# Optimization experiments

Hardware: AMD Instinct MI355X
Metric: run time of the kernel (lower is better)

The kernel has to match this reference:

```python
"""Hybrid conditioned decoder trunk: DEPTH post-norm (DeepNorm) residual layers.
Even layers: gated DeltaNet heads || S5 diagonal-SSM channel groups (one combined input
projection, concatenated outputs, one output projection). Odd layers: short gated conv
channels || differential-attention heads with ALiBi (same pattern). Every layer is followed
by a dense SwiGLU FFN. Every sub-layer is adaLN-modulated by a per-sequence vector c.
Inputs: x (BATCH, SEQ, D_MODEL) f32, c (BATCH, D_MODEL) f32, plus parameters.
Output: (BATCH, SEQ, D_MODEL).
"""
import math
import jax, jax.numpy as jnp
from jax import lax


D_MODEL = 2048
BATCH = 4
SEQ = 2048
DEPTH = 4

D_MIX = D_MODEL
N_EVEN = (DEPTH + 1) // 2
N_ODD = DEPTH // 2
A_WIDTH = D_MIX // 2
A_HEAD_DIM = 128
A_HEADS = A_WIDTH // A_HEAD_DIM
A_CONV = 4
CHUNK = 64
B_WIDTH = D_MIX - A_WIDTH
S5_GROUP = 16
S5_GROUPS = B_WIDTH // S5_GROUP
S5_STATE = 64
C_WIDTH = D_MIX // 2
C_CONV = 3
D_WIDTH = D_MIX - C_WIDTH
DA_HEAD_DIM = 128
DA_HEADS = D_WIDTH // (2 * DA_HEAD_DIM)
Q_BLOCK = 128
D_FF = ((8 * D_MODEL // 3 + 255) // 256) * 256
AB_IN = 4 * A_WIDTH + 2 * A_HEADS + B_WIDTH
CD_IN = 3 * C_WIDTH + 3 * D_WIDTH
ALPHA = (2.0 * DEPTH) ** 0.25
BETA = (8.0 * DEPTH) ** -0.25
EPS = 1e-5


def layer_norm(x, g, b):
    xf = x.astype(jnp.float32)
    mu = jnp.mean(xf, axis=-1, keepdims=True)
    var = jnp.mean(jnp.square(xf - mu), axis=-1, keepdims=True)
    return ((xf - mu) * lax.rsqrt(var + EPS) * g + b).astype(x.dtype)


def rms_norm(x, g):
    xf = x.astype(jnp.float32)
    return xf * lax.rsqrt(jnp.mean(jnp.square(xf), axis=-1, keepdims=True) + EPS) * g


def l2_normalize(t):
    return t * lax.rsqrt(jnp.sum(jnp.square(t), axis=-1, keepdims=True) + 1e-6)


def causal_dwconv(x, w):
    K = w.shape[0]
    L = x.shape[1]
    xp = jnp.pad(x, ((0, 0), (K - 1, 0), (0, 0)))
    return sum(w[k] * xp[:, k:k + L] for k in range(K))


def chunk_gated_delta(q, k, v, g, beta):
    Bsz, H, L, dk = q.shape
    dv = v.shape[-1]
    n = L // CHUNK
    q = q.reshape(Bsz, H, n, CHUNK, dk)
    k = k.reshape(Bsz, H, n, CHUNK, dk)
    v = v.reshape(Bsz, H, n, CHUNK, dv)
    g = jnp.cumsum(g.reshape(Bsz, H, n, CHUNK), axis=-1)
    beta = beta.reshape(Bsz, H, n, CHUNK)
    tril = jnp.tril(jnp.ones((CHUNK, CHUNK), dtype=bool))
    strict = jnp.tril(jnp.ones((CHUNK, CHUNK), dtype=bool), k=-1)
    gdiff = g[..., :, None] - g[..., None, :]
    decay = jnp.where(tril, jnp.exp(jnp.where(tril, gdiff, 0.0)), 0.0)
    k_beta = k * beta[..., None]
    v_beta = v * beta[..., None]
    lower = jnp.where(strict, jnp.einsum('bhnid,bhnjd->bhnij', k_beta, k) * decay, 0.0)
    eye = jnp.eye(CHUNK, dtype=jnp.float32)
    T = lax.linalg.triangular_solve(eye + lower, jnp.broadcast_to(eye, lower.shape),
                                    left_side=True, lower=True, unit_diagonal=True)
    u = jnp.einsum('bhnij,bhnjd->bhnid', T, v_beta)
    w = jnp.einsum('bhnij,bhnjd->bhnid', T, k_beta * jnp.exp(g)[..., None])
    intra = jnp.where(tril, jnp.einsum('bhnid,bhnjd->bhnij', q, k) * decay, 0.0)
    q_decay = q * jnp.exp(g)[..., None]
    k_tail = k * jnp.exp(g[..., -1:] - g)[..., None]
    g_last = jnp.exp(g[..., -1])

    def step(S, inp):
        u_n, w_n, qd_n, a_n, kt_n, gl_n = inp
        v_new = u_n - jnp.einsum('bhik,bhkv->bhiv', w_n, S)
        o_n = jnp.einsum('bhik,bhkv->bhiv', qd_n, S) + jnp.einsum('bhij,bhjv->bhiv', a_n, v_new)
        S = S * gl_n[..., None, None] + jnp.einsum('bhik,bhiv->bhkv', kt_n, v_new)
        return S, o_n

    xs = (jnp.moveaxis(u, 2, 0), jnp.moveaxis(w, 2, 0), jnp.moveaxis(q_decay, 2, 0),
          jnp.moveaxis(intra, 2, 0), jnp.moveaxis(k_tail, 2, 0), jnp.moveaxis(g_last, 2, 0))
    S0 = jnp.zeros((Bsz, H, dk, dv), jnp.float32)
    _, o = lax.scan(step, S0, xs)
    return jnp.moveaxis(o, 0, 2).reshape(Bsz, H, L, dv)


def gated_deltanet(q, k, v, z, b, a, conv_w, a_log, dt_bias, norm_g):
    Bsz, L, _ = q.shape
    out_dtype = z.dtype
    qkv = jax.nn.silu(causal_dwconv(jnp.concatenate([q, k, v], axis=-1), conv_w)).astype(jnp.float32)
    q, k, v = jnp.split(qkv, 3, axis=-1)

    def heads(t):
        return t.reshape(Bsz, L, A_HEADS, A_HEAD_DIM).transpose(0, 2, 1, 3)

    q = l2_normalize(heads(q)) * (A_HEAD_DIM ** -0.5)
    k = l2_normalize(heads(k))
    v = heads(v)
    beta = jax.nn.sigmoid(b.astype(jnp.float32)).transpose(0, 2, 1)
    g = (-jnp.exp(a_log.astype(jnp.float32))
         * jax.nn.softplus(a.astype(jnp.float32) + dt_bias.astype(jnp.float32))).transpose(0, 2, 1)
    o = chunk_gated_delta(q, k, v, g, beta).transpose(0, 2, 1, 3)
    zh = z.astype(jnp.float32).reshape(Bsz, L, A_HEADS, A_HEAD_DIM)
    o = rms_norm(o, norm_g) * jax.nn.silu(zh)
    return o.reshape(Bsz, L, A_WIDTH).astype(out_dtype)


def _ssm_combine(left, right):
    a_l, b_l = left
    a_r, b_r = right
    return a_r * a_l, a_r * b_l + b_r


def s5_ssm(u, a_re, a_im, b_re, b_im, c_re, c_im, d, log_dt, w_glu):
    Bsz, L, _ = u.shape
    uf = u.astype(jnp.float32).reshape(Bsz, L, S5_GROUPS, S5_GROUP)
    lam = lax.complex(a_re.astype(jnp.float32), a_im.astype(jnp.float32))
    delta = jnp.exp(log_dt.astype(jnp.float32))[:, None]
    a_bar = jnp.exp(lam * delta)
    b_mat = lax.complex(b_re.astype(jnp.float32), b_im.astype(jnp.float32))
    b_bar = ((a_bar - 1.0) / lam)[:, :, None] * b_mat
    c_mat = lax.complex(c_re.astype(jnp.float32), c_im.astype(jnp.float32))
    bu = jnp.einsum('gpc,blgc->blgp', b_bar, uf.astype(jnp.complex64))
    a_seq = jnp.broadcast_to(a_bar, bu.shape)
    _, states = lax.associative_scan(_ssm_combine, (a_seq, bu), axis=1)
    y = jnp.einsum('gcp,blgp->blgc', c_mat, states).real + d.astype(jnp.float32) * uf
    y = jax.nn.gelu(y).reshape(Bsz, L, B_WIDTH)
    y = y * jax.nn.sigmoid(y @ w_glu.astype(jnp.float32))
    return y.astype(u.dtype)


def diff_attention(q, k, v, lq1, lk1, lq2, lk2, norm_g, lambda_init):
    Bsz, L, _ = q.shape
    out_dtype = v.dtype
    q = q.astype(jnp.float32).reshape(Bsz, L, DA_HEADS, 2, DA_HEAD_DIM).transpose(0, 2, 3, 1, 4)
    k = k.astype(jnp.float32).reshape(Bsz, L, DA_HEADS, 2, DA_HEAD_DIM).transpose(0, 2, 3, 1, 4)
    v = v.astype(jnp.float32).reshape(Bsz, L, DA_HEADS, 2 * DA_HEAD_DIM).transpose(0, 2, 1, 3)
    lam = (jnp.exp(jnp.sum(lq1.astype(jnp.float32) * lk1.astype(jnp.float32)))
           - jnp.exp(jnp.sum(lq2.astype(jnp.float32) * lk2.astype(jnp.float32))) + lambda_init)
    scale = DA_HEAD_DIM ** -0.5
    slopes = 2.0 ** (-8.0 * jnp.arange(1, DA_HEADS + 1, dtype=jnp.float32) / DA_HEADS)
    nb = L // Q_BLOCK
    q_blocks = jnp.moveaxis(q.reshape(Bsz, DA_HEADS, 2, nb, Q_BLOCK, DA_HEAD_DIM), 3, 0)
    kpos = jnp.arange(L)

    def one_block(args):
        qb, bi = args
        qpos = bi * Q_BLOCK + jnp.arange(Q_BLOCK)
        dist = qpos[:, None] - kpos[None, :]
        bias = -slopes[:, None, None] * dist.astype(jnp.float32)
        s = jnp.einsum('bhiqd,bhikd->bhiqk', qb, k) * scale + bias[None, :, None]
        s = jnp.where(dist >= 0, s, -jnp.inf)
        p = jax.nn.softmax(s, axis=-1)
        attn = p[:, :, 0] - lam * p[:, :, 1]
        return jnp.einsum('bhqk,bhkv->bhqv', attn, v)

    o = lax.map(one_block, (q_blocks, jnp.arange(nb)))
    o = jnp.moveaxis(o, 0, 2).reshape(Bsz, DA_HEADS, L, 2 * DA_HEAD_DIM)
    o = rms_norm(o, norm_g) * (1.0 - lambda_init)
    return o.transpose(0, 2, 1, 3).reshape(Bsz, L, D_WIDTH).astype(out_dtype)


def mixer_ab(h, w_in, w_out, conv_w, a_log, dt_bias, norm_g,
             a_re, a_im, b_re, b_im, c_re, c_im, d, log_dt, w_glu):
    proj = h @ w_in
    offs = [A_WIDTH, 2 * A_WIDTH, 3 * A_WIDTH, 4 * A_WIDTH,
            4 * A_WIDTH + A_HEADS, 4 * A_WIDTH + 2 * A_HEADS]
    q, k, v, z, b, a, u = jnp.split(proj, offs, axis=-1)
    ya = gated_deltanet(q, k, v, z, b, a, conv_w, a_log, dt_bias, norm_g)
    yb = s5_ssm(u, a_re, a_im, b_re, b_im, c_re, c_im, d, log_dt, w_glu)
    return jnp.concatenate([ya, yb], axis=-1) @ w_out


def mixer_cd(h, w_in, w_out, conv_w, lq1, lk1, lq2, lk2, norm_g, lambda_init):
    proj = h @ w_in
    offs = [C_WIDTH, 2 * C_WIDTH, 3 * C_WIDTH, 3 * C_WIDTH + D_WIDTH, 3 * C_WIDTH + 2 * D_WIDTH]
    gb, gc, xc, q, k, v = jnp.split(proj, offs, axis=-1)
    yc = gb * causal_dwconv(gc * xc, conv_w)
    yd = diff_attention(q, k, v, lq1, lk1, lq2, lk2, norm_g, lambda_init)
    return jnp.concatenate([yc, yd], axis=-1) @ w_out


def swiglu(h, w_gate, w_up, w_down):
    return (jax.nn.silu(h @ w_gate) * (h @ w_up)) @ w_down


def setup_inputs(seed: int = 0) -> dict:
    key = jax.random.key(seed)
    ks = iter(jax.random.split(key, 48))
    nrm = lambda shape, s: jax.random.normal(next(ks), shape, jnp.float32) * s
    inp = {}
    inp["x"] = nrm((BATCH, SEQ, D_MODEL), 1.0)
    inp["c"] = nrm((BATCH, D_MODEL), 1.0)
    inp["ada_w"] = nrm((DEPTH, D_MODEL, 6 * D_MODEL), 0.1 * D_MODEL ** -0.5)
    inp["ada_b"] = nrm((DEPTH, 6 * D_MODEL), 0.01)
    inp["ln1_g"] = 1.0 + nrm((DEPTH, D_MODEL), 0.02)
    inp["ln1_b"] = nrm((DEPTH, D_MODEL), 0.02)
    inp["ln2_g"] = 1.0 + nrm((DEPTH, D_MODEL), 0.02)
    inp["ln2_b"] = nrm((DEPTH, D_MODEL), 0.02)
    inp["ffn_w_gate"] = nrm((DEPTH, D_MODEL, D_FF), D_MODEL ** -0.5)
    inp["ffn_w_up"] = nrm((DEPTH, D_MODEL, D_FF), D_MODEL ** -0.5)
    inp["ffn_w_down"] = nrm((DEPTH, D_FF, D_MODEL), BETA * D_FF ** -0.5)
    inp["ab_w_in"] = nrm((N_EVEN, D_MODEL, AB_IN), D_MODEL ** -0.5)
    inp["ab_w_out"] = nrm((N_EVEN, D_MIX, D_MODEL), BETA * D_MIX ** -0.5)
    inp["dn_conv_w"] = nrm((N_EVEN, A_CONV, 3 * A_WIDTH), A_CONV ** -0.5)
    inp["dn_a_log"] = jnp.log(jax.random.uniform(next(ks), (N_EVEN, A_HEADS), jnp.float32, 1.0, 16.0))
    dt = jnp.exp(jax.random.uniform(next(ks), (N_EVEN, A_HEADS), jnp.float32,
                                    math.log(1e-3), math.log(1e-1)))
    inp["dn_dt_bias"] = dt + jnp.log(-jnp.expm1(-dt))
    inp["dn_norm_g"] = 1.0 + nrm((N_EVEN, A_HEAD_DIM), 0.02)
    inp["s5_a_re"] = -0.5 + nrm((N_EVEN, S5_GROUPS, S5_STATE), 0.01)
    inp["s5_a_im"] = math.pi * jnp.arange(S5_STATE, dtype=jnp.float32) + nrm((N_EVEN, S5_GROUPS, S5_STATE), 0.01)
    inp["s5_b_re"] = nrm((N_EVEN, S5_GROUPS, S5_STATE, S5_GROUP), (2 * S5_GROUP) ** -0.5)
    inp["s5_b_im"] = nrm((N_EVEN, S5_GROUPS, S5_STATE, S5_GROUP), (2 * S5_GROUP) ** -0.5)
    inp["s5_c_re"] = nrm((N_EVEN, S5_GROUPS, S5_GROUP, S5_STATE), 0.5)
    inp["s5_c_im"] = nrm((N_EVEN, S5_GROUPS, S5_GROUP, S5_STATE), 0.5)
    inp["s5_d"] = nrm((N_EVEN, S5_GROUPS, S5_GROUP), 1.0)
    inp["s5_log_dt"] = jax.random.uniform(next(ks), (N_EVEN, S5_GROUPS), jnp.float32,
                                          math.log(1e-3), math.log(1e-1))
    inp["s5_w_glu"] = nrm((N_EVEN, B_WIDTH, B_WIDTH), B_WIDTH ** -0.5)
    inp["cd_w_in"] = nrm((N_ODD, D_MODEL, CD_IN), D_MODEL ** -0.5)
    inp["cd_w_out"] = nrm((N_ODD, D_MIX, D_MODEL), BETA * D_MIX ** -0.5)
    inp["sc_conv_w"] = nrm((N_ODD, C_CONV, C_WIDTH), C_CONV ** -0.5)
    inp["da_lq1"] = nrm((N_ODD, DA_HEAD_DIM), 0.1)
    inp["da_lk1"] = nrm((N_ODD, DA_HEAD_DIM), 0.1)
    inp["da_lq2"] = nrm((N_ODD, DA_HEAD_DIM), 0.1)
    inp["da_lk2"] = nrm((N_ODD, DA_HEAD_DIM), 0.1)
    inp["da_norm_g"] = 1.0 + nrm((N_ODD, 2 * DA_HEAD_DIM), 0.02)
    return inp


def reference(x, c, ada_w, ada_b, ln1_g, ln1_b, ln2_g, ln2_b, ffn_w_gate, ffn_w_up, ffn_w_down,
              ab_w_in, ab_w_out, dn_conv_w, dn_a_log, dn_dt_bias, dn_norm_g,
              s5_a_re, s5_a_im, s5_b_re, s5_b_im, s5_c_re, s5_c_im, s5_d, s5_log_dt, s5_w_glu,
              cd_w_in, cd_w_out, sc_conv_w, da_lq1, da_lk1, da_lq2, da_lk2, da_norm_g):
    c_act = jax.nn.silu(c)
    for i in range(DEPTH):
        mod = c_act @ ada_w[i] + ada_b[i]
        sh1, sc1, g1, sh2, sc2, g2 = [m[:, None, :] for m in jnp.split(mod, 6, axis=-1)]
        h = x * (1.0 + sc1) + sh1
        j = i // 2
        if i % 2 == 0:
            y = mixer_ab(h, ab_w_in[j], ab_w_out[j], dn_conv_w[j], dn_a_log[j], dn_dt_bias[j],
                         dn_norm_g[j], s5_a_re[j], s5_a_im[j], s5_b_re[j], s5_b_im[j],
                         s5_c_re[j], s5_c_im[j], s5_d[j], s5_log_dt[j], s5_w_glu[j])
        else:
            lambda_init = 0.8 - 0.6 * math.exp(-0.3 * i)
            y = mixer_cd(h, cd_w_in[j], cd_w_out[j], sc_conv_w[j], da_lq1[j], da_lk1[j],
                         da_lq2[j], da_lk2[j], da_norm_g[j], lambda_init)
        x = layer_norm(ALPHA * x + (1.0 + g1) * y, ln1_g[i], ln1_b[i])
        h = x * (1.0 + sc2) + sh2
        y = swiglu(h, ffn_w_gate[i], ffn_w_up[i], ffn_w_down[i])
        x = layer_norm(ALPHA * x + (1.0 + g2) * y, ln2_g[i], ln2_b[i])
    return x
```

## Files before the change

kernel.hip:

```cpp
#include <hip/hip_runtime.h>
#include <cstdio>
#include <cstdint>
#ifndef MK_MULTI
#define MK_MULTI 0
#endif
namespace pg8 {
#define PG8_LAS __attribute__((address_space(3)))
typedef unsigned short bf16_t;
typedef short bf16x8 __attribute__((ext_vector_type(8)));
typedef float f32x4 __attribute__((ext_vector_type(4)));
typedef unsigned u32x4 __attribute__((ext_vector_type(4)));
constexpr int BM = 256, BK = 64, HALF = 128, HTB = HALF * BK * 2  , STAGE_BYTES = 8 * HTB, NXCD = 8, WGM = 8;

__host__ __device__ __forceinline__ int lds_byte(int r, int c) { const int st = (r >> 4) * 2 + (c >> 5), rr = r & 15, cc = c & 31, ob = rr * 64 + cc * 2; return st * 1024 + (ob ^ (((ob >> 9) & 1) << 5)); }
__host__ __device__ __forceinline__ void stage_rc(int b, int& R, int& C) { const int st = b / 1024, sb = b % 1024, swz = sb ^ (((sb >> 9) & 1) << 5); R = (st >> 1) * 16 + swz / 64; C = (st & 1) * 32 + (swz % 64) / 2; }
__host__ __device__ __forceinline__ int perm32(int rho) { const int n = rho >> 4, i = rho & 15; return 8 * (i >> 2) + 4 * n + (i & 3); }

struct Unit { int pm, pn; };
struct Gemm { const bf16_t* A; const bf16_t* Bt; int M, N, K; };

struct StaticOrder {
    int nM, nN, nwg, G, c;
    __host__ __device__ void init(int M, int N, int G_, int c_) { nM = M / BM; nN = N / BM; nwg = nM * nN; G = G_; c = c_; }
    __host__ __device__ bool next(int i, Unit& u) const {
        const long L = (long)i * G + c; if (L >= nwg) return false;
        int wgid = (int)L; { const int q = nwg / NXCD, r = nwg % NXCD, xcd = wgid % NXCD, off = wgid / NXCD; wgid = (xcd < r ? xcd * (q + 1) : r * (q + 1) + (xcd - r) * q) + off; }
        const int nig = WGM * nN, gid = wgid / nig, fm = gid * WGM, gsz = (nM - fm) < WGM ? (nM - fm) : WGM;
        u.pm = fm + ((wgid % nig) % gsz); u.pn = (wgid % nig) / gsz; return true;
    }
    __device__ __forceinline__ void a_ready(const Unit&) const {}
    __device__ __forceinline__ void done(const Unit&) const {}
};

__device__ __forceinline__ unsigned cvt_pk_bf16(float lo, float hi) { unsigned r; asm volatile("v_cvt_pk_bf16_f32 %0, %1, %2" : "=v"(r) : "v"(lo), "v"(hi)); return r; }
__device__ __forceinline__ float ep_sigmoid(float x) { return __builtin_amdgcn_rcpf(1.0f + __expf(-x)); }
__device__ __forceinline__ float ep_lo(unsigned w) { return __uint_as_float(w << 16); }
__device__ __forceinline__ float ep_hi(unsigned w) { return __uint_as_float(w & 0xffff0000u); }
struct EpiB16 {
    static constexpr bool PERM = true, AFTER_DRAIN = false;
    bf16_t* O; int ldc;
    __device__ __forceinline__ void operator()(const f32x4 (&acc)[2][2][4][2], const Unit& u, int wr, int wc, int fr, int fq) const {
        const int row0 = u.pm * BM + wr * 64 + fr, col0 = u.pn * BM + wc * 32 + 8 * fq;
#pragma unroll
        for (int ai = 0; ai < 2; ++ai)
#pragma unroll
            for (int m = 0; m < 4; ++m) { bf16_t* rowp = O + (size_t)(row0 + ai * HALF + m * 16) * ldc + col0;
#pragma unroll
                for (int bj = 0; bj < 2; ++bj) { const f32x4 v0 = acc[ai][bj][m][0], v1 = acc[ai][bj][m][1];
                    u32x4 w; w.x = cvt_pk_bf16(v0[0], v0[1]); w.y = cvt_pk_bf16(v0[2], v0[3]); w.z = cvt_pk_bf16(v1[0], v1[1]); w.w = cvt_pk_bf16(v1[2], v1[3]);
                    *(u32x4*)(rowp + bj * HALF) = w; } }
    }
};
struct EpiF32o {
    static constexpr bool PERM = false, AFTER_DRAIN = false;
    float* C; int ldc;
    __device__ __forceinline__ void operator()(const f32x4 (&acc)[2][2][4][2], const Unit& u, int wr, int wc, int fr, int fq) const {
        const int row0 = u.pm * BM + wr * 64 + fr, col0 = u.pn * BM + wc * 32 + 4 * fq;
#pragma unroll
        for (int ai = 0; ai < 2; ++ai)
#pragma unroll
            for (int m = 0; m < 4; ++m) { float* rowp = C + (size_t)(row0 + ai * HALF + m * 16) * ldc + col0;
#pragma unroll
                for (int bj = 0; bj < 2; ++bj)
#pragma unroll
                    for (int n = 0; n < 2; ++n) *(f32x4*)(rowp + bj * HALF + n * 16) = acc[ai][bj][m][n]; }
    }
};
struct EpiSwiGlu {
    static constexpr bool PERM = true, AFTER_DRAIN = false;
    bf16_t* O; int ldc;
    __device__ __forceinline__ void operator()(const f32x4 (&acc)[2][2][4][2], const Unit& u, int wr, int wc, int fr, int fq) const {
        const int row0 = u.pm * BM + wr * 64 + fr, col0 = u.pn * HALF + wc * 32 + 8 * fq;
#pragma unroll
        for (int ai = 0; ai < 2; ++ai)
#pragma unroll
            for (int m = 0; m < 4; ++m) { bf16_t* rowp = O + (size_t)(row0 + ai * HALF + m * 16) * ldc + col0;
                float h[8];
#pragma unroll
                for (int n = 0; n < 2; ++n)
#pragma unroll
                    for (int j = 0; j < 4; ++j) { const float g = acc[ai][0][m][n][j], up = acc[ai][1][m][n][j]; h[4 * n + j] = g * ep_sigmoid(g) * up; }
                u32x4 w; w.x = cvt_pk_bf16(h[0], h[1]); w.y = cvt_pk_bf16(h[2], h[3]); w.z = cvt_pk_bf16(h[4], h[5]); w.w = cvt_pk_bf16(h[6], h[7]);
                *(u32x4*)rowp = w; }
    }
};
struct EpiGlu {
    static constexpr bool PERM = true, AFTER_DRAIN = false;
    const bf16_t* Y; int ldy; bf16_t* O; int ldo; int ocol0;
    __device__ __forceinline__ void operator()(const f32x4 (&acc)[2][2][4][2], const Unit& u, int wr, int wc, int fr, int fq) const {
        const int row0 = u.pm * BM + wr * 64 + fr, col0 = u.pn * BM + wc * 32 + 8 * fq;
#pragma unroll
        for (int ai = 0; ai < 2; ++ai)
#pragma unroll
            for (int m = 0; m < 4; ++m) { const size_t row = (size_t)(row0 + ai * HALF + m * 16);
#pragma unroll
                for (int bj = 0; bj < 2; ++bj) { const f32x4 v0 = acc[ai][bj][m][0], v1 = acc[ai][bj][m][1];
                    const u32x4 yv = *(const u32x4*)(Y + row * ldy + col0 + bj * HALF);
                    u32x4 w;
                    w.x = cvt_pk_bf16(ep_lo(yv.x) * ep_sigmoid(v0[0]), ep_hi(yv.x) * ep_sigmoid(v0[1]));
                    w.y = cvt_pk_bf16(ep_lo(yv.y) * ep_sigmoid(v0[2]), ep_hi(yv.y) * ep_sigmoid(v0[3]));
                    w.z = cvt_pk_bf16(ep_lo(yv.z) * ep_sigmoid(v1[0]), ep_hi(yv.z) * ep_sigmoid(v1[1]));
                    w.w = cvt_pk_bf16(ep_lo(yv.w) * ep_sigmoid(v1[2]), ep_hi(yv.w) * ep_sigmoid(v1[3]));
                    *(u32x4*)(O + row * ldo + ocol0 + col0 + bj * HALF) = w; } }
    }
};

template <class Epi, class Sched, bool ALIGN_EPI = false, bool SP2 = false>
__device__ __forceinline__ void gemm_phase(PG8_LAS unsigned char* lds, const Gemm g, const Sched& S, const Epi& E) {
    int tid_ = threadIdx.x; asm volatile("" : "+v"(tid_));   const int tid = tid_, wid = __builtin_amdgcn_readfirstlane(tid >> 6), lane = tid & 63, wr = wid >> 2, wc = wid & 3, fr = lane & 15, fq = lane >> 4;
    const int K = g.K, nt = K / BK;
    unsigned voffA[2], voffB[2];
#pragma unroll
    for (int i = 0; i < 2; ++i) { int R, C; stage_rc(tid * 16 + i * 8192, R, C); const int Rb = Epi::PERM ? ((R & ~31) + perm32(R & 31)) : R;
        voffA[i] = (unsigned)(R * K + C) * 2u; voffB[i] = (unsigned)(Rb * K + C) * 2u; }
    const size_t kstep = (size_t)(BK * 2);
    const size_t hstep = (size_t)HALF * K * 2;
    const size_t tstep = 2 * hstep;
    const unsigned ldsw = (unsigned)wid * 1024u;
    const int aoff = lds_byte(wr * 64 + fr, fq * 8), boff = lds_byte(wc * 32 + fr, fq * 8);
#define PG8_SA(b, h) (((b) * 2 + (h)) * HTB)
#define PG8_SB(b, h) ((4 + (b) * 2 + (h)) * HTB)
#define PG8_STAGE(bufoff, gbase, voff) do { _Pragma("unroll") for (int _i = 0; _i < 2; ++_i) \
        __builtin_amdgcn_global_load_lds((const unsigned*)((const char*)(gbase) + (voff)[_i]), (PG8_LAS unsigned*)(lds + (bufoff) + ldsw + _i * 8192), 16, 0, 0); } while (0)
#define PG8_LDA(dst, b, h) do { _Pragma("unroll") for (int m = 0; m < 4; ++m) _Pragma("unroll") for (int k = 0; k < 2; ++k) dst[m][k] = *(const PG8_LAS bf16x8*)(lds + PG8_SA(b, h) + aoff + m * 2048 + k * 1024); } while (0)
#define PG8_LDB(dst, b, h) do { _Pragma("unroll") for (int n = 0; n < 2; ++n) _Pragma("unroll") for (int k = 0; k < 2; ++k) dst[n][k] = *(const PG8_LAS bf16x8*)(lds + PG8_SB(b, h) + boff + n * 2048 + k * 1024); } while (0)
#define PG8_MMA(ai, bj, At, Bt) do { __builtin_amdgcn_s_setprio(1); _Pragma("unroll") for (int m = 0; m < 4; ++m) _Pragma("unroll") for (int n = 0; n < 2; ++n) _Pragma("unroll") for (int k = 0; k < 2; ++k) \
        acc[ai][bj][m][n] = __builtin_amdgcn_mfma_f32_16x16x32_bf16(Bt[n][k], At[m][k], acc[ai][bj][m][n], 0, 0, 0); __builtin_amdgcn_s_setprio(0); } while (0)
#define PG8_WAIT_V(n) asm volatile("s_waitcnt vmcnt(" #n ")" ::: "memory")
#define PG8_WAIT_L(n) asm volatile("s_waitcnt lgkmcnt(" #n ")" ::: "memory")
#define PG8_BAR __builtin_amdgcn_s_barrier()
#define PG8_SCHED __builtin_amdgcn_sched_barrier(0)
    Unit cur, nxt; int ui = 0;
    if (!S.next(0, cur)) return;
    f32x4 acc[2][2][4][2];
#pragma unroll
    for (int a = 0; a < 2; ++a)
#pragma unroll
        for (int b = 0; b < 2; ++b)
#pragma unroll
            for (int m = 0; m < 4; ++m)
#pragma unroll
                for (int n = 0; n < 2; ++n) acc[a][b][m][n] = (f32x4){0.f, 0.f, 0.f, 0.f};
    bf16x8 At[4][2], B0[2][2], B1[2][2];
    const char* cA = (const char*)g.A + (size_t)cur.pm * tstep; const char* cB = (const char*)g.Bt + (size_t)cur.pn * tstep;
    S.a_ready(cur);
    if constexpr (SP2) {
        PG8_STAGE(PG8_SB(0, 0), cB, voffB); PG8_STAGE(PG8_SB(0, 1), cB + hstep, voffB); PG8_STAGE(PG8_SA(0, 0), cA, voffA); PG8_STAGE(PG8_SA(0, 1), cA + hstep, voffA);
        if (wr == 1) PG8_BAR;
        PG8_WAIT_V(2); PG8_BAR;
        PG8_STAGE(PG8_SB(1, 0), cB + kstep, voffB); PG8_STAGE(PG8_SA(1, 0), cA + kstep, voffA); PG8_STAGE(PG8_SB(1, 1), cB + hstep + kstep, voffB);
        PG8_WAIT_V(6); PG8_BAR;
    } else {
        PG8_STAGE(PG8_SB(0, 0), cB, voffB); PG8_STAGE(PG8_SA(0, 0), cA, voffA); PG8_STAGE(PG8_SB(0, 1), cB + hstep, voffB); PG8_STAGE(PG8_SA(0, 1), cA + hstep, voffA);
        if (wr == 1) PG8_BAR;
        PG8_WAIT_V(4); PG8_BAR;
        PG8_STAGE(PG8_SB(1, 0), cB + kstep, voffB); PG8_STAGE(PG8_SA(1, 0), cA + kstep, voffA); PG8_STAGE(PG8_SB(1, 1), cB + hstep + kstep, voffB);
        PG8_WAIT_V(6); PG8_BAR;
    }
    for (;;) {
        const bool has_next = S.next(ui + 1, nxt);
        const char* nA = has_next ? (const char*)g.A + (size_t)nxt.pm * tstep : cA; const char* nB = has_next ? (const char*)g.Bt + (size_t)nxt.pn * tstep : cB;
        for (int t = 0; t < nt; t += 2) {
            const bool last = (t == nt - 2);
            const char* a1 = cA + (size_t)(t + 1) * kstep;
            const char* a2 = last ? nA : cA + (size_t)(t + 2) * kstep; const char* b2 = last ? nB : cB + (size_t)(t + 2) * kstep;
            const char* a3 = a2 + kstep; const char* b3 = b2 + kstep;
            if (last && has_next) S.a_ready(nxt);
            if constexpr (SP2) {
            PG8_LDB(B0, 0, 0); PG8_LDB(B1, 0, 1); PG8_SCHED; PG8_LDA(At, 0, 0); PG8_STAGE(PG8_SA(1, 1), a1 + hstep, voffA);
            PG8_WAIT_V(8); PG8_WAIT_L(0); PG8_BAR; PG8_MMA(0, 0, At, B0); PG8_MMA(0, 1, At, B1); PG8_BAR; PG8_SCHED;
            PG8_LDA(At, 0, 1); PG8_STAGE(PG8_SB(0, 0), b2, voffB); PG8_STAGE(PG8_SB(0, 1), b2 + hstep, voffB); PG8_STAGE(PG8_SA(0, 0), a2, voffA);
            PG8_WAIT_V(8); PG8_WAIT_L(0); PG8_BAR; PG8_MMA(1, 0, At, B0); PG8_MMA(1, 1, At, B1); PG8_BAR; PG8_SCHED;
            PG8_LDB(B0, 1, 0); PG8_LDB(B1, 1, 1); PG8_SCHED; PG8_LDA(At, 1, 0); PG8_STAGE(PG8_SA(0, 1), a2 + hstep, voffA);
            PG8_WAIT_V(8); PG8_WAIT_L(0); PG8_BAR; PG8_MMA(0, 0, At, B0); PG8_MMA(0, 1, At, B1); PG8_BAR; PG8_SCHED;
            PG8_LDA(At, 1, 1); PG8_STAGE(PG8_SB(1, 0), b3, voffB); PG8_STAGE(PG8_SB(1, 1), b3 + hstep, voffB); PG8_STAGE(PG8_SA(1, 0), a3, voffA);
            PG8_WAIT_V(8); PG8_WAIT_L(0); PG8_BAR; PG8_MMA(1, 0, At, B0); PG8_MMA(1, 1, At, B1); PG8_BAR; PG8_SCHED;
            } else {
            PG8_LDB(B0, 0, 0); PG8_SCHED; PG8_LDA(At, 0, 0); PG8_STAGE(PG8_SA(1, 1), a1 + hstep, voffA);
            PG8_WAIT_L(8); PG8_BAR; PG8_WAIT_L(0); PG8_MMA(0, 0, At, B0); PG8_BAR; PG8_SCHED;
            PG8_LDB(B1, 0, 1); PG8_STAGE(PG8_SB(0, 0), b2, voffB);
            PG8_BAR; PG8_WAIT_L(0); PG8_MMA(0, 1, At, B1); PG8_BAR;
            PG8_LDA(At, 0, 1); PG8_STAGE(PG8_SA(0, 0), a2, voffA);
            PG8_BAR; PG8_WAIT_L(0); PG8_MMA(1, 0, At, B0); PG8_BAR; PG8_SCHED;
            PG8_STAGE(PG8_SB(0, 1), b2 + hstep, voffB);
            PG8_WAIT_V(6); PG8_BAR; PG8_MMA(1, 1, At, B1); PG8_BAR;
            PG8_LDB(B0, 1, 0); PG8_SCHED; PG8_LDA(At, 1, 0); PG8_STAGE(PG8_SA(0, 1), a2 + hstep, voffA);
            PG8_WAIT_L(8); PG8_BAR; PG8_WAIT_L(0); PG8_MMA(0, 0, At, B0); PG8_BAR; PG8_SCHED;
            PG8_LDB(B1, 1, 1); PG8_STAGE(PG8_SB(1, 0), b3, voffB);
            PG8_BAR; PG8_WAIT_L(0); PG8_MMA(0, 1, At, B1); PG8_BAR;
            PG8_LDA(At, 1, 1); PG8_STAGE(PG8_SA(1, 0), a3, voffA);
            PG8_BAR; PG8_WAIT_L(0); PG8_MMA(1, 0, At, B0); PG8_BAR; PG8_SCHED;
            PG8_STAGE(PG8_SB(1, 1), b3 + hstep, voffB);
            PG8_WAIT_V(6); PG8_BAR; PG8_MMA(1, 1, At, B1); PG8_BAR;
            }
        }
        if constexpr (ALIGN_EPI) { if (wr == 0) PG8_BAR; }
        if constexpr (!Epi::AFTER_DRAIN) { E(acc, cur, wr, wc, fr, fq); S.done(cur); }
        if (!has_next) break;
#pragma unroll
        for (int a = 0; a < 2; ++a)
#pragma unroll
            for (int b = 0; b < 2; ++b)
#pragma unroll
                for (int m = 0; m < 4; ++m)
#pragma unroll
                    for (int n = 0; n < 2; ++n) acc[a][b][m][n] = (f32x4){0.f, 0.f, 0.f, 0.f};
        cur = nxt; cA = nA; cB = nB; ++ui;
        if constexpr (ALIGN_EPI) { if (wr == 1) PG8_BAR; }
    }
    PG8_WAIT_V(0);
    if constexpr (!ALIGN_EPI) { if (wr == 0) PG8_BAR; }
    PG8_BAR;
    if constexpr (Epi::AFTER_DRAIN) { E.fused(acc, cur, wr, wc, fr, fq, lds, wid, lane); S.done(cur); }
#undef PG8_SA
#undef PG8_SB
#undef PG8_STAGE
#undef PG8_LDA
#undef PG8_LDB
#undef PG8_MMA
#undef PG8_WAIT_V
#undef PG8_WAIT_L
#undef PG8_BAR
#undef PG8_SCHED
}
}
#define GAS __attribute__((address_space(1)))
#define LAS __attribute__((address_space(3)))
typedef unsigned short bf16;
typedef unsigned v4u __attribute__((ext_vector_type(4)));
typedef unsigned v2u __attribute__((ext_vector_type(2)));
typedef float f32x4 __attribute__((ext_vector_type(4)));
typedef float f32x2 __attribute__((ext_vector_type(2)));
typedef short bf16x8 __attribute__((ext_vector_type(8)));
#define LDS_WAIT() asm volatile("s_waitcnt lgkmcnt(0)" ::: "memory")
__device__ __forceinline__ unsigned f2bf(float f) { unsigned u = __builtin_bit_cast(unsigned, f); return (u + 0x7fffu + ((u >> 16) & 1u)) >> 16; }
__device__ __forceinline__ unsigned pk2(float lo, float hi) { return f2bf(lo) | (f2bf(hi) << 16); }
__device__ __forceinline__ float bf2f(unsigned short b) { return __uint_as_float(((unsigned)b) << 16); }
__device__ __forceinline__ float lo_bf(unsigned w) { return __uint_as_float(w << 16); }
__device__ __forceinline__ float hi_bf(unsigned w) { return __uint_as_float(w & 0xffff0000u); }
__device__ __forceinline__ float wave_sum(float v) {
#pragma unroll
    for (int o = 1; o < 64; o <<= 1) v += __shfl_xor(v, o);
    return v;
}
__device__ __forceinline__ float sigmoid_f(float x) { return 1.0f / (1.0f + __expf(-x)); }
__device__ __forceinline__ float silu_f(float x) { return x / (1.0f + __expf(-x)); }
__device__ __forceinline__ f32x4 mfma16(bf16x8 a, bf16x8 b, f32x4 c) { return __builtin_amdgcn_mfma_f32_16x16x32_bf16(a, b, c, 0, 0, 0); }
#define XB_TMO      128
#define XB_XCNT(j)  (256  + 64 * (j))
#define XB_XSUB(j)  (1280 + 64 * (j))
#define XB_XGEN(j)  (2304 + 64 * (j))
#define XB_TOP      3328
#define XB_TOPGEN   3392
#define XCD_BAR_WORDS 3456
#define XB_SPIN_CAP (1u << 18)

__device__ __forceinline__ unsigned xb_ld(unsigned* p)              { return __hip_atomic_load(p, __ATOMIC_RELAXED, __HIP_MEMORY_SCOPE_AGENT); }
__device__ __forceinline__ unsigned xb_add(unsigned* p, unsigned v) { return __hip_atomic_fetch_add(p, v, __ATOMIC_RELAXED, __HIP_MEMORY_SCOPE_AGENT); }
__device__ __forceinline__ unsigned xb_xcc_id() { return (unsigned)__builtin_amdgcn_s_getreg((3 << 11) | 20) & 0xFu; }
#define XB_SPIN(cond, bar) do { unsigned _sp = 0; while (cond) { __builtin_amdgcn_s_sleep(1); \
    if ((++_sp & 255u) == 0u) { if (xb_ld(&(bar)[XB_TMO])) break; if (_sp > XB_SPIN_CAP) { atomicAdd(&(bar)[XB_TMO], 1u); break; } } } } while (0)

struct XcdBarrier {
    unsigned* bar; unsigned x;
    volatile LAS unsigned* st;
};

__device__ __forceinline__ XcdBarrier xcd_barrier_post(unsigned* bar, volatile LAS unsigned* st) {
    XcdBarrier b; b.bar = bar; b.x = xb_xcc_id(); b.st = st;
    if (threadIdx.x == 0) (void)xb_add(&bar[XB_XCNT(b.x)], 1u);
    return b;
}
__device__ __forceinline__ void xcd_barrier_complete(unsigned* bar, unsigned x, unsigned& nloc, unsigned& nx) {
    const unsigned G = gridDim.x * gridDim.y * gridDim.z;
    unsigned sum, cnt, mine, sp = 0u;
    for (;;) {
        sum = 0u; cnt = 0u; mine = 0u;
#pragma unroll
        for (unsigned j = 0; j < 16; ++j) { const unsigned c = xb_ld(&bar[XB_XCNT(j)]); sum += c; cnt += (c > 0u) ? 1u : 0u; mine = (j == x) ? c : mine; }
        if (sum == G) break;
        __builtin_amdgcn_s_sleep(1);
        if ((++sp & 255u) == 0u) { if (xb_ld(&bar[XB_TMO])) break; if (sp > XB_SPIN_CAP) { atomicAdd(&bar[XB_TMO], 1u); break; } }
    }
    nloc = mine > 0u ? mine : 1u; nx = cnt > 0u ? cnt : 1u;
}

__device__ __forceinline__ void xcd_barrier(const XcdBarrier& b) {
    asm volatile("s_waitcnt vmcnt(0)" ::: "memory");
    __syncthreads();
    if (threadIdx.x == 0) {
        unsigned* bar = b.bar;
        __builtin_amdgcn_s_waitcnt(0);
        unsigned nloc = b.st[0], nx = b.st[1];
        if (nloc == 0u) { xcd_barrier_complete(bar, b.x, nloc, nx); b.st[0] = nloc; b.st[1] = nx; }
        const unsigned old = xb_add(&bar[XB_XSUB(b.x)], 1u);
        const unsigned gen = old / nloc;
        if (old + 1u == (gen + 1u) * nloc) {
            __builtin_amdgcn_fence(__ATOMIC_RELEASE, "agent");
            asm volatile("s_waitcnt vmcnt(0)" ::: "memory");
            const unsigned og = xb_add(&bar[XB_TOP], 1u);
            const unsigned tg = og / nx;
            if (og + 1u == (tg + 1u) * nx) xb_add(&bar[XB_TOPGEN], 1u);
            else XB_SPIN(xb_ld(&bar[XB_TOPGEN]) == tg, bar);
            __builtin_amdgcn_fence(__ATOMIC_ACQUIRE, "agent");
            xb_add(&bar[XB_XGEN(b.x)], 1u);
            asm volatile("s_waitcnt vmcnt(0)" ::: "memory");
        } else {
            XB_SPIN(xb_ld(&bar[XB_XGEN(b.x)]) == gen, bar);
            __builtin_amdgcn_fence(__ATOMIC_ACQUIRE, "agent");
            asm volatile("s_waitcnt vmcnt(0)" ::: "memory");
        }
    }
    __syncthreads();
}

constexpr int BATCH = 4, SEQ = 2048, DM = 2048, MTOK = BATCH * SEQ, DFF = 5632, PLD = 6144, NIN_E = 5376, NIN_O = 6144;
constexpr int NPH = 34;
constexpr float ALPHA_DN = 1.6817928305074290f;
constexpr float LN_EPS = 1e-5f;
constexpr float LOG2E = 1.4426950408889634f;
constexpr size_t MiB = 1u << 20;
constexpr size_t WS_CTL = 0, CTL_ZERO_BYTES = 1 * MiB;
constexpr size_t WS_WIN = 2 * MiB, WIN_STRIDE = 24 * MiB;
constexpr size_t WS_WOUT = 98 * MiB, WOUT_STRIDE = 8 * MiB;
constexpr size_t WS_WGLU = 130 * MiB, WGLU_STRIDE = 2 * MiB;
constexpr size_t WS_WGU = 134 * MiB, WGU_STRIDE = 44 * MiB;
constexpr size_t WS_WDN = 310 * MiB, WDN_STRIDE = 22 * MiB;
constexpr size_t WS_X = 398 * MiB;
constexpr size_t WS_H = 462 * MiB;
constexpr size_t WS_PROJ = 494 * MiB;
constexpr size_t WS_MIX = 590 * MiB;
constexpr size_t WS_Y = 622 * MiB;
constexpr size_t WS_HID = 686 * MiB;
constexpr size_t WS_MOD = 774 * MiB;
constexpr size_t WS_YPRE = 775 * MiB;
constexpr size_t WS_ODN = 791 * MiB;
constexpr size_t WS_CHU = 823 * MiB, WS_CHW = 839 * MiB, WS_CHQD = 855 * MiB, WS_CHKT = 871 * MiB;
constexpr size_t WS_CHA = 887 * MiB;
constexpr size_t WS_CHGL = 895 * MiB;
constexpr size_t WS_S5END = 896 * MiB;
constexpr size_t WS_END = 897 * MiB;
constexpr int CW_BAR = 4096;
constexpr int LDS_BYTES = 147456, LDS_MISC = 143360;

struct Args { const float* in[34]; float* out; unsigned char* ws; int ph_lo, ph_hi; };

__device__ __forceinline__ int dest_row(int mode, int n) {
    if (mode == 1) return n < 4096 ? n : (n < 4112 ? n + 1024 : n - 16);
    if (mode == 2) return ((n >> 7) << 8) + (n & 127);
    if (mode == 3) return ((n >> 7) << 8) + 128 + (n & 127);
    return n;
}
__device__ __forceinline__ void transpose_item(const float* __restrict__ W, int K, int N, bf16* WT, int mode, LAS float* scr, int kb, int nb, int lane) {
    const int k0 = kb * 64, n0 = nb * 64, cq = lane & 15, rq = lane >> 4, n = n0 + 4 * cq;
#pragma unroll 4
    for (int i = 0; i < 16; ++i) { const int kk = 4 * i + rq; f32x4 v = (f32x4){0.f, 0.f, 0.f, 0.f};
        if (n < N) v = *(const f32x4*)(W + (size_t)(k0 + kk) * N + n);
        LAS float* s = scr + kk * 65 + 4 * cq; s[0] = v.x; s[1] = v.y; s[2] = v.z; s[3] = v.w; }
    LDS_WAIT();
    const int c = lane & 7;
#pragma unroll
    for (int j = 0; j < 8; ++j) { const int nn = 8 * j + (lane >> 3), ng = n0 + nn;
        if (ng < N) { const LAS float* s = scr + (8 * c) * 65 + nn;
            v4u o; o.x = pk2(s[0], s[65]); o.y = pk2(s[130], s[195]); o.z = pk2(s[260], s[325]); o.w = pk2(s[390], s[455]);
            *(v4u*)(WT + (size_t)dest_row(mode, ng) * K + k0 + 8 * c) = o; } }
    LDS_WAIT();
}
__device__ __forceinline__ void p0a_phase(LAS unsigned char* lds, const Args& A, int G) {
    int tid_ = threadIdx.x; asm volatile("" : "+v"(tid_)); const int tid = tid_, lane = tid & 63, wave = __builtin_amdgcn_readfirstlane(tid >> 6);
    unsigned char* ws = A.ws;
    {
        LAS float* cact = (LAS float*)lds;
        LAS float* red = (LAS float*)(lds + 32768);
        const float* c = A.in[1]; const float* ada_w = A.in[2]; const float* ada_b = A.in[3]; float* MOD = (float*)(ws + WS_MOD);
        for (int e = tid; e < 4 * 2048; e += 512) { const float cv = c[e]; cact[e] = cv / (1.0f + expf(-cv)); }
        __syncthreads();
        for (int it = blockIdx.x; it < 192; it += G) {
            const int layer = it / 48, cg = it % 48;
            const float* Wl = ada_w + (size_t)layer * 2048 * 12288 + cg * 256 + 4 * lane;
            f32x4 acc[4];
#pragma unroll
            for (int b = 0; b < 4; ++b) acc[b] = (f32x4){0.f, 0.f, 0.f, 0.f};
            const int kbeg = wave * 256;
#pragma unroll 2
            for (int k = kbeg; k < kbeg + 256; k += 4) {
                const f32x4 w0 = *(const f32x4*)(Wl + (size_t)(k + 0) * 12288), w1 = *(const f32x4*)(Wl + (size_t)(k + 1) * 12288);
                const f32x4 w2 = *(const f32x4*)(Wl + (size_t)(k + 2) * 12288), w3 = *(const f32x4*)(Wl + (size_t)(k + 3) * 12288);
#pragma unroll
                for (int b = 0; b < 4; ++b) { const f32x4 cv = *(const LAS f32x4*)(cact + b * 2048 + k); acc[b] += cv.x * w0 + cv.y * w1 + cv.z * w2 + cv.w * w3; }
            }
#pragma unroll
            for (int b = 0; b < 4; ++b) *(LAS f32x4*)(red + (wave * 4 + b) * 256 + 4 * lane) = acc[b];
            __syncthreads();
            { const int b = tid >> 7, c0 = 2 * (tid & 127); float s0 = 0.f, s1 = 0.f;
#pragma unroll
              for (int w = 0; w < 8; ++w) { s0 += red[(w * 4 + b) * 256 + c0]; s1 += red[(w * 4 + b) * 256 + c0 + 1]; }
              const int col = cg * 256 + c0;
              MOD[(size_t)(layer * 4 + b) * 12288 + col] = s0 + ada_b[layer * 12288 + col];
              MOD[(size_t)(layer * 4 + b) * 12288 + col + 1] = s1 + ada_b[layer * 12288 + col + 1]; }
            __syncthreads();
        }
    }
    {
        LAS float* scr = (LAS float*)(lds + wave * 16896);
        const int gw = blockIdx.x * 8 + wave, NGW = G * 8;
        constexpr int I_FF = 32 * 88, I_ABI = 32 * 81, I_CDI = 32 * 96, I_OUT = 32 * 32, I_GLU = 16 * 16;
        constexpr int NITEMS = 12 * I_FF + 2 * I_ABI + 2 * I_CDI + 4 * I_OUT + 2 * I_GLU;
        for (int it = gw; it < NITEMS; it += NGW) {
            int r = it;
            const float* W; int K, N, mode, NB; bf16* WT;
            if (r < 4 * I_FF) { const int l = r / I_FF; r -= l * I_FF; W = A.in[8] + (size_t)l * 2048 * DFF; K = 2048; N = DFF; mode = 2; NB = 88; WT = (bf16*)(ws + WS_WGU + l * WGU_STRIDE); }
            else if ((r -= 4 * I_FF) < 4 * I_FF) { const int l = r / I_FF; r -= l * I_FF; W = A.in[9] + (size_t)l * 2048 * DFF; K = 2048; N = DFF; mode = 3; NB = 88; WT = (bf16*)(ws + WS_WGU + l * WGU_STRIDE); }
            else if ((r -= 4 * I_FF) < 4 * I_FF) { const int l = r / I_FF; r -= l * I_FF; W = A.in[10] + (size_t)l * DFF * 2048; K = DFF; N = 2048; mode = 0; NB = 32; WT = (bf16*)(ws + WS_WDN + l * WDN_STRIDE); }
            else if ((r -= 4 * I_FF) < 2 * I_ABI) { const int j = r / I_ABI; r -= j * I_ABI; W = A.in[11] + (size_t)j * 2048 * 5136; K = 2048; N = 5136; mode = 1; NB = 81; WT = (bf16*)(ws + WS_WIN + (2 * j) * WIN_STRIDE); }
            else if ((r -= 2 * I_ABI) < 2 * I_CDI) { const int j = r / I_CDI; r -= j * I_CDI; W = A.in[26] + (size_t)j * 2048 * 6144; K = 2048; N = 6144; mode = 0; NB = 96; WT = (bf16*)(ws + WS_WIN + (2 * j + 1) * WIN_STRIDE); }
            else if ((r -= 2 * I_CDI) < 2 * I_OUT) { const int j = r / I_OUT; r -= j * I_OUT; W = A.in[12] + (size_t)j * 2048 * 2048; K = 2048; N = 2048; mode = 0; NB = 32; WT = (bf16*)(ws + WS_WOUT + (2 * j) * WOUT_STRIDE); }
            else if ((r -= 2 * I_OUT) < 2 * I_OUT) { const int j = r / I_OUT; r -= j * I_OUT; W = A.in[27] + (size_t)j * 2048 * 2048; K = 2048; N = 2048; mode = 0; NB = 32; WT = (bf16*)(ws + WS_WOUT + (2 * j + 1) * WOUT_STRIDE); }
            else { r -= 2 * I_OUT; const int j = r / I_GLU; r -= j * I_GLU; W = A.in[25] + (size_t)j * 1024 * 1024; K = 1024; N = 1024; mode = 0; NB = 16; WT = (bf16*)(ws + WS_WGLU + j * WGLU_STRIDE); }
            transpose_item(W, K, N, WT, mode, scr, r / NB, r % NB, lane);
        }
    }
}
__device__ __forceinline__ void modulate_phase(const float* X, const float* MODl  , int sh_off, int sc_off, bf16* H, int G) {
    const size_t nth = (size_t)G * 512;
    int tid_ = threadIdx.x; asm volatile("" : "+v"(tid_));
    for (size_t e = (size_t)blockIdx.x * 512 + tid_; e < (size_t)MTOK * DM / 8; e += nth) {
        const int m = (int)(e >> 8), c8 = (int)(e & 255) * 8, b = m >> 11;
        const f32x4 x0 = *(const f32x4*)(X + (size_t)m * DM + c8), x1 = *(const f32x4*)(X + (size_t)m * DM + c8 + 4);
        const float* mb = MODl + (size_t)b * 12288;
        const f32x4 s0 = *(const f32x4*)(mb + sc_off + c8), s1 = *(const f32x4*)(mb + sc_off + c8 + 4);
        const f32x4 h0 = *(const f32x4*)(mb + sh_off + c8), h1 = *(const f32x4*)(mb + sh_off + c8 + 4);
        const f32x4 o0 = x0 * (1.0f + s0) + h0, o1 = x1 * (1.0f + s1) + h1;
        v4u w; w.x = pk2(o0.x, o0.y); w.y = pk2(o0.z, o0.w); w.z = pk2(o1.x, o1.y); w.w = pk2(o1.z, o1.w);
        *(v4u*)(H + (size_t)m * DM + c8) = w;
    }
}
__device__ __forceinline__ void ln_phase(const float* Xin, const float* Y, float* Xout, bf16* H, const float* MODg  ,
                                         const float* lng, const float* lnb, const float* MODn  , int sh_off, int sc_off, int G) {
    int tid_ = threadIdx.x; asm volatile("" : "+v"(tid_)); const int lane = tid_ & 63, gw = blockIdx.x * 8 + (tid_ >> 6), NGW = G * 8;
    for (int m = gw; m < MTOK; m += NGW) {
        const int b = m >> 11;
        const float* xr = Xin + (size_t)m * DM + 4 * lane; const float* yr = Y + (size_t)m * DM + 4 * lane; const float* gr = MODg + (size_t)b * 12288 + 4 * lane;
        f32x4 v[8]; float s = 0.f;
#pragma unroll
        for (int j = 0; j < 8; ++j) { const f32x4 x = *(const f32x4*)(xr + 256 * j), y = *(const f32x4*)(yr + 256 * j), g = *(const f32x4*)(gr + 256 * j);
            v[j] = ALPHA_DN * x + (1.0f + g) * y; s += (v[j].x + v[j].y) + (v[j].z + v[j].w); }
        const float mean = wave_sum(s) * (1.0f / DM); float s2 = 0.f;
#pragma unroll
        for (int j = 0; j < 8; ++j) { v[j] = v[j] - mean; s2 += (v[j].x * v[j].x + v[j].y * v[j].y) + (v[j].z * v[j].z + v[j].w * v[j].w); }
        const float rstd = 1.0f / sqrtf(wave_sum(s2) * (1.0f / DM) + LN_EPS);
#pragma unroll
        for (int j = 0; j < 8; ++j) { const int col = 4 * lane + 256 * j;
            const f32x4 o = v[j] * rstd * *(const f32x4*)(lng + col) + *(const f32x4*)(lnb + col);
            *(f32x4*)(Xout + (size_t)m * DM + col) = o;
            if (MODn) { const float* mb = MODn + (size_t)b * 12288 + col; const f32x4 hh = o * (1.0f + *(const f32x4*)(mb + sc_off)) + *(const f32x4*)(mb + sh_off);
                v2u w; w.x = pk2(hh.x, hh.y); w.y = pk2(hh.z, hh.w); *(v2u*)(H + (size_t)m * DM + col) = w; } }
    }
}

__device__ __forceinline__ void shortconv_phase(const bf16* PROJ, const float* cw  , bf16* MIX, int G) {
    const size_t nth = (size_t)G * 512;
    int tid_ = threadIdx.x; asm volatile("" : "+v"(tid_));
    for (size_t e = (size_t)blockIdx.x * 512 + tid_; e < (size_t)MTOK * 128; e += nth) {
        const int m = (int)(e >> 7), c8 = (int)(e & 127) * 8, t = m & (SEQ - 1);
        float acc[8];
#pragma unroll
        for (int i = 0; i < 8; ++i) acc[i] = 0.f;
#pragma unroll
        for (int kk = 0; kk < 3; ++kk) {
            if (t - 2 + kk >= 0) {
                const bf16* row = PROJ + (size_t)(m - 2 + kk) * PLD;
                const v4u g = *(const v4u*)(row + 1024 + c8), x = *(const v4u*)(row + 2048 + c8);
                const f32x4 w0 = *(const f32x4*)(cw + kk * 1024 + c8), w1 = *(const f32x4*)(cw + kk * 1024 + c8 + 4);
                acc[0] += w0.x * lo_bf(g.x) * lo_bf(x.x); acc[1] += w0.y * hi_bf(g.x) * hi_bf(x.x);
                acc[2] += w0.z * lo_bf(g.y) * lo_bf(x.y); acc[3] += w0.w * hi_bf(g.y) * hi_bf(x.y);
                acc[4] += w1.x * lo_bf(g.z) * lo_bf(x.z); acc[5] += w1.y * hi_bf(g.z) * hi_bf(x.z);
                acc[6] += w1.z * lo_bf(g.w) * lo_bf(x.w); acc[7] += w1.w * hi_bf(g.w) * hi_bf(x.w);
            }
        }
        const v4u gb = *(const v4u*)(PROJ + (size_t)m * PLD + c8);
        v4u w; w.x = pk2(lo_bf(gb.x) * acc[0], hi_bf(gb.x) * acc[1]); w.y = pk2(lo_bf(gb.y) * acc[2], hi_bf(gb.y) * acc[3]);
        w.z = pk2(lo_bf(gb.z) * acc[4], hi_bf(gb.z) * acc[5]); w.w = pk2(lo_bf(gb.w) * acc[6], hi_bf(gb.w) * acc[7]);
        *(v4u*)(MIX + (size_t)m * DM + c8) = w;
    }
}

__device__ __forceinline__ void attn_phase(LAS unsigned char* lds, const bf16* PROJ, bf16* MIX, const float* lq1, const float* lk1, const float* lq2, const float* lk2,
                                           const float* norm_g, float lambda_init, int G) {
    int tid_ = threadIdx.x; asm volatile("" : "+v"(tid_)); const int tid = tid_, lane = tid & 63, w = __builtin_amdgcn_readfirstlane(tid >> 6), q4 = lane >> 4, l15 = lane & 15, mi = w >> 2, wq = w & 3;
    float lam;
    { float s1 = lq1[lane] * lk1[lane] + lq1[lane + 64] * lk1[lane + 64], s2 = lq2[lane] * lk2[lane] + lq2[lane + 64] * lk2[lane + 64];
      s1 = wave_sum(s1); s2 = wave_sum(s2); lam = expf(s1) - expf(s2) + lambda_init; }
    LAS unsigned char* K0 = lds; LAS unsigned char* K1 = lds + 17408; LAS unsigned char* VT = lds + 34816; LAS unsigned char* XCH = lds;
    LAS unsigned char* Kmine = mi ? K1 : K0;
    const float c1 = 0.08838834764831845f * LOG2E;
    for (int u = blockIdx.x; u < 256; u += G) {
        const int b = u >> 6, h = (u >> 4) & 3, p = u & 15;
        const float sl2 = exp2f(-2.0f * (float)(h + 1)) * LOG2E;
        const bf16* base = PROJ + (size_t)b * SEQ * PLD;
        for (int half = 0; half < 2; ++half) {
            const int qb = half ? 31 - p : p;
            const int qloc = 16 * wq + l15;
            bf16x8 qf[4];
            { const bf16* qp = base + (size_t)(64 * qb + qloc) * PLD + 3072 + h * 256 + mi * 128 + 8 * q4;
#pragma unroll
              for (int sk = 0; sk < 4; ++sk) qf[sk] = *(const bf16x8*)(qp + 32 * sk); }
            f32x4 O[16];
#pragma unroll
            for (int mt = 0; mt < 16; ++mt) O[mt] = (f32x4){0.f, 0.f, 0.f, 0.f};
            float m_run = -1e30f, l_part = 0.f;
            v4u rk0[2], rk1[2], rv[4];
#define ATT_LOAD(kt_) do { const bf16* tb = base + (size_t)(64 * (kt_)) * PLD + h * 256; \
                _Pragma("unroll") for (int j = 0; j < 2; ++j) { const int c = tid + 512 * j, key = c >> 4, ch = c & 15; \
                    rk0[j] = *(const v4u*)(tb + (size_t)key * PLD + 4096 + 8 * ch); rk1[j] = *(const v4u*)(tb + (size_t)key * PLD + 4096 + 128 + 8 * ch); } \
                _Pragma("unroll") for (int j = 0; j < 4; ++j) { const int c = tid + 512 * j, key = c >> 5, ch = c & 31; rv[j] = *(const v4u*)(tb + (size_t)key * PLD + 5120 + 8 * ch); } } while (0)
            ATT_LOAD(0);
            for (int kt = 0; kt <= qb; ++kt) {
                __syncthreads();
#pragma unroll
                for (int j = 0; j < 2; ++j) { const int c = tid + 512 * j, key = c >> 4, ch = c & 15;
                    *(LAS v4u*)(K0 + key * 272 + ch * 16) = rk0[j]; *(LAS v4u*)(K1 + key * 272 + ch * 16) = rk1[j]; }
#pragma unroll
                for (int j = 0; j < 4; ++j) { const int c = tid + 512 * j, key = c >> 5, ch = c & 31;
                    LAS unsigned short* vp = (LAS unsigned short*)VT + (8 * ch) * 72 + key;
                    vp[0 * 72] = (unsigned short)(rv[j].x & 0xffffu); vp[1 * 72] = (unsigned short)(rv[j].x >> 16);
                    vp[2 * 72] = (unsigned short)(rv[j].y & 0xffffu); vp[3 * 72] = (unsigned short)(rv[j].y >> 16);
                    vp[4 * 72] = (unsigned short)(rv[j].z & 0xffffu); vp[5 * 72] = (unsigned short)(rv[j].z >> 16);
                    vp[6 * 72] = (unsigned short)(rv[j].w & 0xffffu); vp[7 * 72] = (unsigned short)(rv[j].w >> 16); }
                __syncthreads();
                if (kt < qb) ATT_LOAD(kt + 1);
                f32x4 s[4];
#pragma unroll
                for (int t16 = 0; t16 < 4; ++t16) { f32x4 acc = (f32x4){0.f, 0.f, 0.f, 0.f};
#pragma unroll
                    for (int sk = 0; sk < 4; ++sk) { const bf16x8 a = *(const LAS bf16x8*)(Kmine + (16 * t16 + l15) * 272 + (32 * sk + 8 * q4) * 2); acc = mfma16(a, qf[sk], acc); }
                    s[t16] = acc; }
                const int dq = 64 * (qb - kt) + qloc; const bool diag = (kt == qb);
                float mx = -1e30f;
#pragma unroll
                for (int t16 = 0; t16 < 4; ++t16)
#pragma unroll
                    for (int r = 0; r < 4; ++r) { const int kl = 16 * t16 + 4 * q4 + r; float v = s[t16][r] * c1 - sl2 * (float)(dq - kl);
                        if (diag && kl > qloc) v = -1e30f; s[t16][r] = v; mx = fmaxf(mx, v); }
                mx = fmaxf(mx, __shfl_xor(mx, 16)); mx = fmaxf(mx, __shfl_xor(mx, 32));
                const float mn = fmaxf(m_run, mx), alpha = __builtin_amdgcn_exp2f(m_run - mn); m_run = mn;
                float ps = 0.f;
#pragma unroll
                for (int t16 = 0; t16 < 4; ++t16)
#pragma unroll
                    for (int r = 0; r < 4; ++r) { const float pv = __builtin_amdgcn_exp2f(s[t16][r] - mn); s[t16][r] = pv; ps += pv; }
                l_part = l_part * alpha + ps;
#pragma unroll
                for (int mt = 0; mt < 16; ++mt) O[mt] = O[mt] * alpha;
                bf16x8 pf[2];
#pragma unroll
                for (int ks = 0; ks < 2; ++ks) { v4u pw; pw.x = pk2(s[2 * ks][0], s[2 * ks][1]); pw.y = pk2(s[2 * ks][2], s[2 * ks][3]); pw.z = pk2(s[2 * ks + 1][0], s[2 * ks + 1][1]); pw.w = pk2(s[2 * ks + 1][2], s[2 * ks + 1][3]);
                    pf[ks] = __builtin_bit_cast(bf16x8, pw); }
#pragma unroll
                for (int mt = 0; mt < 16; ++mt)
#pragma unroll
                    for (int ks = 0; ks < 2; ++ks) { const LAS unsigned char* vp = VT + (16 * mt + l15) * 144 + (32 * ks + 4 * q4) * 2;
                        const v2u a0 = *(const LAS v2u*)vp, a1 = *(const LAS v2u*)(vp + 32);
                        v4u aw; aw.x = a0.x; aw.y = a0.y; aw.z = a1.x; aw.w = a1.y;
                        O[mt] = mfma16(__builtin_bit_cast(bf16x8, aw), pf[ks], O[mt]); }
            }
#undef ATT_LOAD
            float lt = l_part; lt += __shfl_xor(lt, 16); lt += __shfl_xor(lt, 32); const float inv = 1.0f / lt;
            __syncthreads();
            if (mi == 1) {
#pragma unroll
                for (int mt = 0; mt < 16; ++mt) *(LAS f32x4*)(XCH + ((wq * 16 + mt) * 64 + lane) * 16) = O[mt] * inv;
            }
            __syncthreads();
            if (mi == 0) {
                float ss = 0.f;
#pragma unroll
                for (int mt = 0; mt < 16; ++mt) { const f32x4 o1 = *(const LAS f32x4*)(XCH + ((wq * 16 + mt) * 64 + lane) * 16); const f32x4 o = O[mt] * inv - lam * o1; O[mt] = o;
                    ss += (o.x * o.x + o.y * o.y) + (o.z * o.z + o.w * o.w); }
                ss += __shfl_xor(ss, 16); ss += __shfl_xor(ss, 32);
                const float rs = (1.0f / sqrtf(ss * (1.0f / 256.0f) + LN_EPS)) * (1.0f - lambda_init);
                bf16* orow = MIX + (size_t)(b * SEQ + 64 * qb + qloc) * DM + 1024 + h * 256 + 4 * q4;
#pragma unroll
                for (int mt = 0; mt < 16; ++mt) { const f32x4 g = *(const f32x4*)(norm_g + 16 * mt + 4 * q4); const f32x4 o = O[mt] * rs * g;
                    v2u wv; wv.x = pk2(o.x, o.y); wv.y = pk2(o.z, o.w); *(v2u*)(orow + 16 * mt) = wv; }
            }
            __syncthreads();
        }
    }
}

__device__ __forceinline__ float softplus_f(float x) { return x > 20.0f ? x : log1pf(expf(x)); }
__device__ __forceinline__ void dn_prep_phase(LAS unsigned char* lds, const bf16* PROJ, const float* conv_w  , const float* a_log, const float* dt_bias,
                                              bf16* CHU, bf16* CHW, bf16* CHQD, bf16* CHKT, bf16* CHA, float* CHGL, int G) {
    int tid_ = threadIdx.x; asm volatile("" : "+v"(tid_)); const int tid = tid_, lane = tid & 63, w = __builtin_amdgcn_readfirstlane(tid >> 6), q4 = lane >> 4, l15 = lane & 15;
    LAS unsigned char* Q16 = lds; LAS unsigned char* K16 = lds + 17408;
    LAS float* VF = (LAS float*)(lds + 34816); LAS float* WF = (LAS float*)(lds + 68608);
    LAS float* LF = (LAS float*)(lds + 102400);
    LAS float* RQ = (LAS float*)(lds + 119808); LAS float* RK = RQ + 64; LAS float* BETA = RQ + 128; LAS float* GC = RQ + 192;
    for (int u = blockIdx.x; u < 1024; u += G) {
        const int b = u >> 8, h = (u >> 5) & 7, n = u & 31, m0 = b * SEQ + 64 * n, t0 = 64 * n;
#pragma unroll
        for (int sel = 0; sel < 3; ++sel) {
            const int col = sel * 1024 + h * 128 + 2 * lane;
            float cw0[4], cw1[4];
#pragma unroll
            for (int kk = 0; kk < 4; ++kk) { const f32x2 c2 = *(const f32x2*)(conv_w + kk * 3072 + col); cw0[kk] = c2.x; cw1[kk] = c2.y; }
            unsigned xr[11];
#pragma unroll
            for (int r = 0; r < 11; ++r) { const int tl = 8 * w + r - 3; xr[r] = (t0 + tl >= 0) ? *(const unsigned*)(PROJ + (size_t)(m0 + tl) * PLD + col) : 0u; }
#pragma unroll
            for (int t = 0; t < 8; ++t) {
                float y0 = 0.f, y1 = 0.f;
#pragma unroll
                for (int kk = 0; kk < 4; ++kk) { y0 += cw0[kk] * lo_bf(xr[t + kk]); y1 += cw1[kk] * hi_bf(xr[t + kk]); }
                y0 = silu_f(y0); y1 = silu_f(y1);
                const int i = 8 * w + t;
                if (sel < 2) { const float ss = wave_sum(y0 * y0 + y1 * y1); const float r = 1.0f / sqrtf(ss + 1e-6f);
                    if (lane == 0) { if (sel == 0) RQ[i] = r * 0.08838834764831845f; else RK[i] = r; }
                    *(LAS unsigned*)((sel == 0 ? Q16 : K16) + i * 272 + lane * 4) = pk2(y0, y1); }
                else *(LAS f32x2*)(VF + i * 132 + 2 * lane) = (f32x2){y0, y1};
            }
        }
        if (w == 0) {
            const float bv = bf2f(PROJ[(size_t)(m0 + lane) * PLD + 5120 + h]), av = bf2f(PROJ[(size_t)(m0 + lane) * PLD + 5128 + h]);
            float g = -expf(a_log[h]) * softplus_f(av + dt_bias[h]);
#pragma unroll
            for (int o = 1; o < 64; o <<= 1) { const float tv = __shfl_up(g, o); if (lane >= o) g += tv; }
            BETA[lane] = sigmoid_f(bv); GC[lane] = g;
        }
        __syncthreads();
        {
            const int prod = w >> 2, mt = w & 3; const LAS unsigned char* Ab = prod ? Q16 : K16;
            bf16x8 af[4];
#pragma unroll
            for (int sk = 0; sk < 4; ++sk) af[sk] = *(const LAS bf16x8*)(Ab + (16 * mt + l15) * 272 + (32 * sk + 8 * q4) * 2);
#pragma unroll
            for (int nt = 0; nt < 4; ++nt) { f32x4 acc = (f32x4){0.f, 0.f, 0.f, 0.f};
#pragma unroll
                for (int sk = 0; sk < 4; ++sk) { const bf16x8 bb = *(const LAS bf16x8*)(K16 + (16 * nt + l15) * 272 + (32 * sk + 8 * q4) * 2); acc = mfma16(af[sk], bb, acc); }
                const int jn = 16 * nt + l15; const float rkj = RK[jn], gj = GC[jn];
#pragma unroll
                for (int r = 0; r < 4; ++r) { const int i = 16 * mt + 4 * q4 + r; const float dec = expf(fminf(GC[i] - gj, 0.0f));
                    if (prod == 0) LF[i * 68 + jn] = (jn < i) ? acc[r] * BETA[i] * RK[i] * rkj * dec : 0.0f;
                    else CHA[(size_t)u * 4096 + i * 64 + jn] = (bf16)f2bf((jn <= i) ? acc[r] * RQ[i] * rkj * dec : 0.0f); }
            }
        }
#pragma unroll 4
        for (int it = 0; it < 16; ++it) { const int e = tid + 512 * it, i = e >> 7, d = e & 127;
            const float kn = bf2f(*(const LAS unsigned short*)(K16 + i * 272 + d * 2)) * RK[i], qn = bf2f(*(const LAS unsigned short*)(Q16 + i * 272 + d * 2)) * RQ[i];
            const float eg = expf(GC[i]), be = BETA[i];
            CHQD[(size_t)u * 8192 + e] = (bf16)f2bf(qn * eg);
            WF[i * 132 + d] = kn * be * eg; VF[i * 132 + d] *= be; }
#pragma unroll 4
        for (int it = 0; it < 16; ++it) { const int e = tid + 512 * it, d = e >> 6, i = e & 63;
            const float kn = bf2f(*(const LAS unsigned short*)(K16 + i * 272 + d * 2)) * RK[i];
            CHKT[(size_t)u * 8192 + e] = (bf16)f2bf(kn * expf(GC[63] - GC[i])); }
        __syncthreads();
        if (tid < 256) {
            const LAS float* X = (tid < 128) ? (VF + tid) : (WF + (tid - 128));
            const LAS float* LFo = LF; asm volatile("" : "+v"(LFo)); asm volatile("" : "+v"(X));
            float x[64];
#pragma unroll
            for (int i = 0; i < 64; ++i) {
                float acc = X[i * 132];
#pragma unroll
                for (int jb = 0; jb < (i + 3) / 4; ++jb) { const f32x4 l4 = *(const LAS f32x4*)(LFo + i * 68 + 4 * jb);
                    if (4 * jb + 0 < i) acc -= l4.x * x[4 * jb + 0];
                    if (4 * jb + 1 < i) acc -= l4.y * x[4 * jb + 1];
                    if (4 * jb + 2 < i) acc -= l4.z * x[4 * jb + 2];
                    if (4 * jb + 3 < i) acc -= l4.w * x[4 * jb + 3]; }
                x[i] = acc;
            }
            bf16* dst = (tid < 128) ? (CHU + (size_t)u * 8192 + tid) : (CHW + (size_t)u * 8192 + (tid - 128));
#pragma unroll
            for (int i = 0; i < 64; ++i) dst[i * 128] = (bf16)f2bf(x[i]);
            if (tid == 0) CHGL[u] = expf(GC[63]);
        }
        __syncthreads();
    }
}

__device__ __forceinline__ void dn_scan_phase(LAS unsigned char* lds, const bf16* CHU, const bf16* CHW, const bf16* CHQD, const bf16* CHKT, const bf16* CHA, const float* CHGL, float* ODN, int G) {
    int tid_ = threadIdx.x; asm volatile("" : "+v"(tid_)); const int tid = tid_, lane = tid & 63, w = __builtin_amdgcn_readfirstlane(tid >> 6), q4 = lane >> 4, l15 = lane & 15;
    LAS unsigned char* Wt = lds; LAS unsigned char* QDt = lds + 17408; LAS unsigned char* KTt = lds + 34816; LAS unsigned char* At = lds + 53248;
    LAS unsigned char* Ut = lds + 62464; LAS unsigned char* St = lds + 67584; LAS unsigned char* VNt = lds + 76288;
    const int mt = w >> 1, nt = w & 1;
    for (int u = blockIdx.x; u < 128; u += G) {
        const int bh = u >> 2, sl = u & 3, b = bh >> 3, h = bh & 7;
        __syncthreads();
        for (int e = tid; e < 8704 / 4; e += 512) ((LAS unsigned*)St)[e] = 0u;
        f32x4 Sr[2]; Sr[0] = (f32x4){0.f, 0.f, 0.f, 0.f}; Sr[1] = (f32x4){0.f, 0.f, 0.f, 0.f};
        v4u rw[2], rq[2], rk[2], ra, ru;
        ru = (v4u){0u, 0u, 0u, 0u};
#define DNS_LOAD(ch_) do { const size_t cb = (size_t)(ch_) * 8192; \
            _Pragma("unroll") for (int j = 0; j < 2; ++j) { const int c = tid + 512 * j; rw[j] = *(const v4u*)(CHW + cb + 8 * c); rq[j] = *(const v4u*)(CHQD + cb + 8 * c); rk[j] = *(const v4u*)(CHKT + cb + 8 * c); } \
            ra = *(const v4u*)(CHA + (size_t)(ch_) * 4096 + 8 * tid); \
            if (tid < 256) ru = *(const v4u*)(CHU + cb + (tid >> 2) * 128 + 32 * sl + (tid & 3) * 8); } while (0)
        DNS_LOAD(bh * 32);
        for (int n = 0; n < 32; ++n) {
            const int chunk = bh * 32 + n, m0 = b * SEQ + 64 * n;
#pragma unroll
            for (int j = 0; j < 2; ++j) { const int c = tid + 512 * j;
                *(LAS v4u*)(Wt + (c >> 4) * 272 + (c & 15) * 16) = rw[j]; *(LAS v4u*)(QDt + (c >> 4) * 272 + (c & 15) * 16) = rq[j];
                *(LAS v4u*)(KTt + (c >> 3) * 144 + (c & 7) * 16) = rk[j]; }
            *(LAS v4u*)(At + (tid >> 3) * 144 + (tid & 7) * 16) = ra;
            if (tid < 256) *(LAS v4u*)(Ut + (tid >> 2) * 80 + (tid & 3) * 16) = ru;
            __syncthreads();
            if (n < 31) DNS_LOAD(chunk + 1);
            const float gl = CHGL[chunk];
            {
                f32x4 acc = (f32x4){0.f, 0.f, 0.f, 0.f};
#pragma unroll
                for (int sk = 0; sk < 4; ++sk) { const bf16x8 a = *(const LAS bf16x8*)(Wt + (16 * mt + l15) * 272 + (32 * sk + 8 * q4) * 2);
                    const bf16x8 bb = *(const LAS bf16x8*)(St + (16 * nt + l15) * 272 + (32 * sk + 8 * q4) * 2); acc = mfma16(a, bb, acc); }
                float vn[4];
#pragma unroll
                for (int r = 0; r < 4; ++r) vn[r] = bf2f(*(const LAS unsigned short*)(Ut + (16 * mt + 4 * q4 + r) * 80 + (16 * nt + l15) * 2)) - acc[r];
                v2u pw; pw.x = pk2(vn[0], vn[1]); pw.y = pk2(vn[2], vn[3]);
                *(LAS v2u*)(VNt + (16 * nt + l15) * 144 + (16 * mt + 4 * q4) * 2) = pw;
            }
            __syncthreads();
            {
                f32x4 acc = (f32x4){0.f, 0.f, 0.f, 0.f};
#pragma unroll
                for (int sk = 0; sk < 4; ++sk) { const bf16x8 a = *(const LAS bf16x8*)(QDt + (16 * mt + l15) * 272 + (32 * sk + 8 * q4) * 2);
                    const bf16x8 bb = *(const LAS bf16x8*)(St + (16 * nt + l15) * 272 + (32 * sk + 8 * q4) * 2); acc = mfma16(a, bb, acc); }
#pragma unroll
                for (int sk = 0; sk < 2; ++sk) { const bf16x8 a = *(const LAS bf16x8*)(At + (16 * mt + l15) * 144 + (32 * sk + 8 * q4) * 2);
                    const bf16x8 bb = *(const LAS bf16x8*)(VNt + (16 * nt + l15) * 144 + (32 * sk + 8 * q4) * 2); acc = mfma16(a, bb, acc); }
                float* op = ODN + (size_t)(m0 + 16 * mt + 4 * q4) * 1024 + h * 128 + 32 * sl + 16 * nt + l15;
#pragma unroll
                for (int r = 0; r < 4; ++r) op[(size_t)r * 1024] = acc[r];
            }
#pragma unroll
            for (int dvt = 0; dvt < 2; ++dvt) { f32x4 acc = Sr[dvt] * gl;
#pragma unroll
                for (int sk = 0; sk < 2; ++sk) { const bf16x8 a = *(const LAS bf16x8*)(KTt + (16 * w + l15) * 144 + (32 * sk + 8 * q4) * 2);
                    const bf16x8 bb = *(const LAS bf16x8*)(VNt + (16 * dvt + l15) * 144 + (32 * sk + 8 * q4) * 2); acc = mfma16(a, bb, acc); }
                Sr[dvt] = acc; }
            __syncthreads();
#pragma unroll
            for (int dvt = 0; dvt < 2; ++dvt) { v2u pw; pw.x = pk2(Sr[dvt][0], Sr[dvt][1]); pw.y = pk2(Sr[dvt][2], Sr[dvt][3]);
                *(LAS v2u*)(St + (16 * dvt + l15) * 272 + (16 * w + 4 * q4) * 2) = pw; }
        }
#undef DNS_LOAD
    }
}
__device__ __forceinline__ void dn_gate_phase(const float* ODN, const bf16* PROJ, const float* norm_g, bf16* MIX, int G) {
    int tid_ = threadIdx.x; asm volatile("" : "+v"(tid_)); const int lane = tid_ & 63, gw = blockIdx.x * 8 + (tid_ >> 6), NGW = G * 8;
    const f32x2 g2 = *(const f32x2*)(norm_g + 2 * lane);
    for (int it = gw; it < MTOK * 8; it += NGW) { const int m = it >> 3, h = it & 7;
        const f32x2 o = *(const f32x2*)(ODN + (size_t)m * 1024 + h * 128 + 2 * lane);
        const float ss = wave_sum(o.x * o.x + o.y * o.y), r = 1.0f / sqrtf(ss * (1.0f / 128.0f) + LN_EPS);
        const unsigned zz = *(const unsigned*)(PROJ + (size_t)m * PLD + 3072 + h * 128 + 2 * lane);
        *(unsigned*)(MIX + (size_t)m * DM + h * 128 + 2 * lane) = pk2(o.x * r * g2.x * silu_f(lo_bf(zz)), o.y * r * g2.y * silu_f(hi_bf(zz))); }
}

__device__ __forceinline__ void sincos_cw(float x, float& s, float& c) {
    const float kf = rintf(x * 0.6366197723675814f); const int k = (int)kf;
    float r = fmaf(kf, -1.5703125f, x); r = fmaf(kf, -4.837512969970703125e-4f, r); r = fmaf(kf, -7.54978995489188216e-8f, r);
    const float r2 = r * r;
    const float sp = r + r * r2 * (-1.6666654611e-1f + r2 * (8.3321608736e-3f + r2 * (-1.9515295891e-4f)));
    const float cp = 1.0f - 0.5f * r2 + r2 * r2 * (4.166664568298827e-2f + r2 * (-1.388731625493765e-3f + r2 * 2.443315711809948e-5f));
    const int qd = k & 3;
    s = (qd == 0) ? sp : (qd == 1) ? cp : (qd == 2) ? -sp : -cp;
    c = (qd == 0) ? cp : (qd == 1) ? -sp : (qd == 2) ? -cp : sp;
}
struct S5Par { float abr, abi; float bbr[16], bbi[16]; };
__device__ __forceinline__ void s5_params(S5Par& P, const float* a_re, const float* a_im, const float* b_re, const float* b_im, const float* log_dt, int g, int lane) {
    const float are = a_re[g * 64 + lane], aim = a_im[g * 64 + lane], dt = expf(log_dt[g]);
    const float er = expf(are * dt); float sn, cs; sincos_cw(aim * dt, sn, cs);
    P.abr = er * cs; P.abi = er * sn;
    const float nr = P.abr - 1.0f, ni = P.abi, den = 1.0f / (are * are + aim * aim);
    const float cr = (nr * are + ni * aim) * den, ci = (ni * are - nr * aim) * den;
    const float* br = b_re + (size_t)(g * 64 + lane) * 16; const float* bi = b_im + (size_t)(g * 64 + lane) * 16;
#pragma unroll
    for (int c4 = 0; c4 < 4; ++c4) { const f32x4 r4 = *(const f32x4*)(br + 4 * c4), i4 = *(const f32x4*)(bi + 4 * c4);
#pragma unroll
        for (int j = 0; j < 4; ++j) { P.bbr[4 * c4 + j] = cr * r4[j] - ci * i4[j]; P.bbi[4 * c4 + j] = cr * i4[j] + ci * r4[j]; } }
}
#define S5_STEP(ubp_) do { const v4u ua = *(const LAS v4u*)(ubp_), ub2 = *(const LAS v4u*)((ubp_) + 16); float uu[16]; \
        uu[0] = lo_bf(ua.x); uu[1] = hi_bf(ua.x); uu[2] = lo_bf(ua.y); uu[3] = hi_bf(ua.y); uu[4] = lo_bf(ua.z); uu[5] = hi_bf(ua.z); uu[6] = lo_bf(ua.w); uu[7] = hi_bf(ua.w); \
        uu[8] = lo_bf(ub2.x); uu[9] = hi_bf(ub2.x); uu[10] = lo_bf(ub2.y); uu[11] = hi_bf(ub2.y); uu[12] = lo_bf(ub2.z); uu[13] = hi_bf(ub2.z); uu[14] = lo_bf(ub2.w); uu[15] = hi_bf(ub2.w); \
        float br_ = 0.f, bi_ = 0.f; _Pragma("unroll") for (int c = 0; c < 16; ++c) { br_ += P.bbr[c] * uu[c]; bi_ += P.bbi[c] * uu[c]; } \
        const float nr_ = P.abr * sr - P.abi * si + br_, ni_ = P.abr * si + P.abi * sr + bi_; sr = nr_; si = ni_; } while (0)
__device__ __forceinline__ void s5_pass1(LAS unsigned char* lds, const bf16* PROJ, const float* a_re, const float* a_im, const float* b_re, const float* b_im, const float* log_dt,
                                         float* S5END, int first, int nblk) {
    int tid_ = threadIdx.x; asm volatile("" : "+v"(tid_)); const int tid = tid_, lane = tid & 63, w = __builtin_amdgcn_readfirstlane(tid >> 6);
    LAS unsigned char* ub = lds + w * 2048;
    for (int bi = (int)blockIdx.x - first; bi < 256; bi += nblk) {
        const int b = bi >> 6, g = bi & 63;
        S5Par P; s5_params(P, a_re, a_im, b_re, b_im, log_dt, g, lane);
        float sr = 0.f, si = 0.f;
        for (int sb = 0; sb < 4; ++sb) {
            const bf16* up = PROJ + (size_t)(b * SEQ + w * 256 + sb * 64 + lane) * PLD + 4096 + 16 * g;
            const v4u u0 = *(const v4u*)up, u1 = *(const v4u*)(up + 8);
            LDS_WAIT();
            *(LAS v4u*)(ub + lane * 32) = u0; *(LAS v4u*)(ub + lane * 32 + 16) = u1;
            LDS_WAIT();
            for (int tt = 0; tt < 64; ++tt) { S5_STEP(ub + tt * 32); }
        }
        *(f32x2*)(S5END + ((size_t)(bi * 8 + w) * 64 + lane) * 2) = (f32x2){sr, si};
    }
}
__device__ __forceinline__ float gelu_tanh_f(float y) { const float a = 0.7978845608028654f * (y + 0.044715f * y * y * y); const float t = 1.0f - 2.0f / (__expf(2.0f * a) + 1.0f); return 0.5f * y * (1.0f + t); }
__device__ __forceinline__ void s5_pass2(LAS unsigned char* lds, const bf16* PROJ, const float* a_re, const float* a_im, const float* b_re, const float* b_im, const float* c_re, const float* c_im,
                                         const float* dvec, const float* log_dt, const float* S5END, bf16* YPRE, int first, int nblk) {
    int tid_ = threadIdx.x; asm volatile("" : "+v"(tid_)); const int tid = tid_, lane = tid & 63, w = __builtin_amdgcn_readfirstlane(tid >> 6);
    LAS float* CL = (LAS float*)lds;
    LAS unsigned char* ub = lds + 8192 + w * 2048;
    LAS f32x2* SB = (LAS f32x2*)(lds + 24576 + w * 8320);
    for (int bi = (int)blockIdx.x - first; bi < 256; bi += nblk) {
        const int b = bi >> 6, g = bi & 63;
        __syncthreads();
        for (int e = tid; e < 1024; e += 512) { const int p = e >> 4, c = e & 15; CL[e * 2] = c_re[(size_t)(g * 16 + c) * 64 + p]; CL[e * 2 + 1] = c_im[(size_t)(g * 16 + c) * 64 + p]; }
        __syncthreads();
        S5Par P; s5_params(P, a_re, a_im, b_re, b_im, log_dt, g, lane);
        float sr = 0.f, si = 0.f;
        { float pr = P.abr, pi = P.abi;
#pragma unroll
          for (int k = 0; k < 8; ++k) { const float t = pr * pr - pi * pi; pi = 2.0f * pr * pi; pr = t; }
          for (int i = 0; i < w; ++i) { const f32x2 e = *(const f32x2*)(S5END + ((size_t)(bi * 8 + i) * 64 + lane) * 2);
              const float nr = sr * pr - si * pi + e.x, ni = sr * pi + si * pr + e.y; sr = nr; si = ni; } }
        const int tq = lane >> 2, cg = lane & 3;
        const f32x4 d4 = *(const f32x4*)(dvec + g * 16 + 4 * cg);
        for (int sb = 0; sb < 4; ++sb) {
            const int trow = b * SEQ + w * 256 + sb * 64;
            { const bf16* up = PROJ + (size_t)(trow + lane) * PLD + 4096 + 16 * g; const v4u u0 = *(const v4u*)up, u1 = *(const v4u*)(up + 8);
              LDS_WAIT(); *(LAS v4u*)(ub + lane * 32) = u0; *(LAS v4u*)(ub + lane * 32 + 16) = u1; LDS_WAIT(); }
            for (int blk = 0; blk < 4; ++blk) {
#pragma unroll 4
                for (int tt = 0; tt < 16; ++tt) { S5_STEP(ub + (blk * 16 + tt) * 32); SB[tt * 65 + lane] = (f32x2){sr, si}; }
                LDS_WAIT();
                float y0 = 0.f, y1 = 0.f, y2 = 0.f, y3 = 0.f;
#pragma unroll 8
                for (int p = 0; p < 64; ++p) { const f32x2 s = SB[tq * 65 + p]; const f32x4 c0 = *(const LAS f32x4*)(CL + p * 32 + 8 * cg), c1 = *(const LAS f32x4*)(CL + p * 32 + 8 * cg + 4);
                    y0 += c0.x * s.x - c0.y * s.y; y1 += c0.z * s.x - c0.w * s.y; y2 += c1.x * s.x - c1.y * s.y; y3 += c1.z * s.x - c1.w * s.y; }
                const v2u uw = *(const LAS v2u*)(ub + (blk * 16 + tq) * 32 + 8 * cg);
                y0 += d4.x * lo_bf(uw.x); y1 += d4.y * hi_bf(uw.x); y2 += d4.z * lo_bf(uw.y); y3 += d4.w * hi_bf(uw.y);
                v2u o; o.x = pk2(gelu_tanh_f(y0), gelu_tanh_f(y1)); o.y = pk2(gelu_tanh_f(y2), gelu_tanh_f(y3));
                *(v2u*)(YPRE + (size_t)(trow + blk * 16 + tq) * 1024 + 16 * g + 4 * cg) = o;
                LDS_WAIT();
            }
        }
    }
}

#ifndef PH_MASK
#define PH_MASK 0xffffffffu
#endif
#define EN(k) (((PH_MASK) >> (k)) & 1u)
__global__ void __launch_bounds__(512, 2) fwd(Args args) {
    extern __shared__ __attribute__((aligned(16))) unsigned char lds_raw[];
    LAS unsigned char* lds = (LAS unsigned char*)lds_raw;
    const int tid = threadIdx.x, G = gridDim.x;
    unsigned char* ws = args.ws;
    const int lo = args.ph_lo, hi = args.ph_hi;
    volatile LAS unsigned* MISC = (volatile LAS unsigned*)(lds + LDS_MISC);
    if (tid < 8) MISC[tid] = 0u;
    __syncthreads();
    XcdBarrier bar; bar.bar = (unsigned*)(ws + WS_CTL) + CW_BAR; bar.x = 0; bar.st = nullptr;
    if (hi - lo > 1) bar = xcd_barrier_post((unsigned*)(ws + WS_CTL) + CW_BAR, MISC);
#define IN(k) (lo <= (k) && (k) < hi)
#define SEAM(k) do { if ((k) + 1 < hi) xcd_barrier(bar); } while (0)
    float* X = (float*)(ws + WS_X); bf16* H = (bf16*)(ws + WS_H); bf16* PROJ = (bf16*)(ws + WS_PROJ); bf16* MIX = (bf16*)(ws + WS_MIX);
    float* Y = (float*)(ws + WS_Y); bf16* HID = (bf16*)(ws + WS_HID); float* MOD = (float*)(ws + WS_MOD); bf16* YPRE = (bf16*)(ws + WS_YPRE); float* ODN = (float*)(ws + WS_ODN);
    bf16* CHU = (bf16*)(ws + WS_CHU); bf16* CHW = (bf16*)(ws + WS_CHW); bf16* CHQD = (bf16*)(ws + WS_CHQD); bf16* CHKT = (bf16*)(ws + WS_CHKT); bf16* CHA = (bf16*)(ws + WS_CHA);
    float* CHGL = (float*)(ws + WS_CHGL); float* S5END = (float*)(ws + WS_S5END);

    if (IN(0)) { if (EN(0)) p0a_phase(lds, args, G); SEAM(0); }
    if (IN(1)) { if (EN(1)) modulate_phase(args.in[0], MOD, 0, 2048, H, G); SEAM(1); }

#pragma nounroll
    for (int i = 0; i < 4; ++i) {
        const int j = i >> 1; const bool odd = (i & 1) != 0;
        int p = 2 + j * 16 + (odd ? 9 : 0);
        const float* MODl = MOD + (size_t)i * 4 * 12288;
        const float* Xin = (i == 0) ? args.in[0] : X;
        if (IN(p)) {
            pg8::Gemm g{H, (const bf16*)(ws + WS_WIN + i * WIN_STRIDE), MTOK, odd ? NIN_O : NIN_E, DM}; pg8::StaticOrder S; S.init(MTOK, g.N, G, (int)blockIdx.x);
            pg8::EpiB16 E{PROJ, PLD};
            if (EN(2)) pg8::gemm_phase<pg8::EpiB16, pg8::StaticOrder, true, true>(lds, g, S, E);
            SEAM(p);
        }
        ++p;
        if (!odd) {
            const float* a_re = args.in[17] + (size_t)j * 4096; const float* a_im = args.in[18] + (size_t)j * 4096;
            const float* b_re = args.in[19] + (size_t)j * 65536; const float* b_im = args.in[20] + (size_t)j * 65536;
            const float* c_re = args.in[21] + (size_t)j * 65536; const float* c_im = args.in[22] + (size_t)j * 65536;
            const float* s5d = args.in[23] + (size_t)j * 1024; const float* log_dt = args.in[24] + (size_t)j * 64;
            if (IN(p)) {
                if (EN(3)) dn_prep_phase(lds, PROJ, args.in[13] + (size_t)j * 4 * 3072, args.in[14] + j * 8, args.in[15] + j * 8, CHU, CHW, CHQD, CHKT, CHA, CHGL, G);
                if (EN(4)) s5_pass1(lds, PROJ, a_re, a_im, b_re, b_im, log_dt, S5END, 0, G);
                SEAM(p);
            }
            ++p;
            if (IN(p)) {
                const int first = (G >= 256) ? 128 : 0;
                if (EN(5)) if ((int)blockIdx.x < 128 || first == 0) dn_scan_phase(lds, CHU, CHW, CHQD, CHKT, CHA, CHGL, ODN, (first == 0) ? G : 128);
                if (EN(6)) if ((int)blockIdx.x >= first) s5_pass2(lds, PROJ, a_re, a_im, b_re, b_im, c_re, c_im, s5d, log_dt, S5END, YPRE, first, G - first);
                SEAM(p);
            }
            ++p;
            if (IN(p)) {
                pg8::Gemm g{YPRE, (const bf16*)(ws + WS_WGLU + j * WGLU_STRIDE), MTOK, 1024, 1024}; pg8::StaticOrder S; S.init(MTOK, 1024, G, (int)blockIdx.x);
                pg8::EpiGlu E{YPRE, 1024, MIX, DM, 1024};
                if (EN(7)) pg8::gemm_phase<pg8::EpiGlu, pg8::StaticOrder, true, true>(lds, g, S, E);
                if (EN(8)) dn_gate_phase(ODN, PROJ, args.in[16] + j * 128, MIX, G);
                SEAM(p);
            }
            ++p;
        } else {
            if (IN(p)) {
                if (EN(9)) shortconv_phase(PROJ, args.in[28] + (size_t)j * 3 * 1024, MIX, G);
                const float lambda_init = (i == 1) ? 0.35550906759277307f : 0.55605818415556050f;
                if (EN(10)) attn_phase(lds, PROJ, MIX, args.in[29] + j * 128, args.in[30] + j * 128, args.in[31] + j * 128, args.in[32] + j * 128, args.in[33] + j * 256, lambda_init, G);
                SEAM(p);
            }
            ++p;
        }
        if (IN(p)) {
            pg8::Gemm g{MIX, (const bf16*)(ws + WS_WOUT + i * WOUT_STRIDE), MTOK, DM, DM}; pg8::StaticOrder S; S.init(MTOK, DM, G, (int)blockIdx.x);
            pg8::EpiF32o E{Y, DM};
            if (EN(11)) pg8::gemm_phase<pg8::EpiF32o, pg8::StaticOrder, true, true>(lds, g, S, E);
            SEAM(p);
        }
        ++p;
        if (IN(p)) { if (EN(12)) ln_phase(Xin, Y, X, H, MODl + 4096, args.in[4] + i * DM, args.in[5] + i * DM, MODl, 6144, 8192, G); SEAM(p); }
        ++p;
        if (IN(p)) {
            pg8::Gemm g{H, (const bf16*)(ws + WS_WGU + i * WGU_STRIDE), MTOK, 2 * DFF, DM}; pg8::StaticOrder S; S.init(MTOK, 2 * DFF, G, (int)blockIdx.x);
            pg8::EpiSwiGlu E{HID, DFF};
            if (EN(13)) pg8::gemm_phase<pg8::EpiSwiGlu, pg8::StaticOrder, true, true>(lds, g, S, E);
            SEAM(p);
        }
        ++p;
        if (IN(p)) {
            pg8::Gemm g{HID, (const bf16*)(ws + WS_WDN + i * WDN_STRIDE), MTOK, DM, DFF}; pg8::StaticOrder S; S.init(MTOK, DM, G, (int)blockIdx.x);
            pg8::EpiF32o E{Y, DM};
            if (EN(14)) pg8::gemm_phase<pg8::EpiF32o, pg8::StaticOrder, true, true>(lds, g, S, E);
            SEAM(p);
        }
        ++p;
        if (IN(p)) {
            if (EN(15)) { if (i < 3) ln_phase(X, Y, X, H, MODl + 10240, args.in[6] + i * DM, args.in[7] + i * DM, MODl + 4 * 12288, 0, 2048, G);
            else ln_phase(X, Y, args.out, H, MODl + 10240, args.in[6] + i * DM, args.in[7] + i * DM, nullptr, 0, 0, G); }
            SEAM(p);
        }
        ++p;
    }
#undef IN
#undef SEAM
}

extern "C" void kernel_launch(void* const* d_in, const int* in_sizes, int n_in, void* d_out, int out_size, void* d_ws, size_t ws_size, hipStream_t stream) {
    static int grid = 0;
    if (grid == 0) {
        if (n_in != 34 || in_sizes[0] != MTOK * DM || out_size != MTOK * DM || ws_size < WS_END) {
            fprintf(stderr, "kernel_launch: unexpected shapes (n_in %d, in0 %d, out %d, ws %zu < %zu); nothing launched\n", n_in, n_in > 0 ? in_sizes[0] : -1, out_size, ws_size, (size_t)WS_END); grid = -1; return; }
        int dev = 0, cus = 0;
        if (hipGetDevice(&dev) != hipSuccess || hipDeviceGetAttribute(&cus, hipDeviceAttributeMultiprocessorCount, dev) != hipSuccess) { fprintf(stderr, "kernel_launch: device query failed\n"); grid = -1; return; }
        if (hipFuncSetAttribute((const void*)fwd, hipFuncAttributeMaxDynamicSharedMemorySize, LDS_BYTES) != hipSuccess) { fprintf(stderr, "kernel_launch: hipFuncSetAttribute failed\n"); grid = -1; return; }
        int per_cu = 0;
        if (hipOccupancyMaxActiveBlocksPerMultiprocessor(&per_cu, (const void*)fwd, 512, LDS_BYTES) != hipSuccess || per_cu < 1) fprintf(stderr, "kernel_launch: note: occupancy query reports %d\n", per_cu);
        (void)hipGetLastError();
        grid = cus;
    }
    if (grid < 0) return;
    if (hipMemsetAsync((char*)d_ws + WS_CTL, 0, CTL_ZERO_BYTES, stream) != hipSuccess) { fprintf(stderr, "kernel_launch: memset failed\n"); return; }
    Args a{};
    for (int i = 0; i < 34; ++i) a.in[i] = (const float*)d_in[i];
    a.out = (float*)d_out; a.ws = (unsigned char*)d_ws;
#if MK_MULTI
    for (int p = 0; p < NPH; ++p) { a.ph_lo = p; a.ph_hi = p + 1; hipLaunchKernelGGL(fwd, dim3(grid), dim3(512), LDS_BYTES, stream, a); }
#else
    a.ph_lo = 0; a.ph_hi = NPH; hipLaunchKernelGGL(fwd, dim3(grid), dim3(512), LDS_BYTES, stream, a);
#endif
    const hipError_t le = hipPeekAtLastError();
    if (le != hipSuccess) fprintf(stderr, "kernel_launch: launch failed: %s\n", hipGetErrorName(le));
}
```

Baseline: 5.468 ms.

## Replace sequential S5 scan with chunked MFMA kernel, transpose-read V, ping-pong X

```diff
diff --git a/kernel.hip b/kernel.hip
--- a/kernel.hip
+++ b/kernel.hip
@@ -246,6 +246,8 @@
 __device__ __forceinline__ float sigmoid_f(float x) { return 1.0f / (1.0f + __expf(-x)); }
 __device__ __forceinline__ float silu_f(float x) { return x / (1.0f + __expf(-x)); }
 __device__ __forceinline__ f32x4 mfma16(bf16x8 a, bf16x8 b, f32x4 c) { return __builtin_amdgcn_mfma_f32_16x16x32_bf16(a, b, c, 0, 0, 0); }
+typedef short s16x4 __attribute__((ext_vector_type(4)));
+__device__ __forceinline__ s16x4 ds_tr16(const LAS unsigned char* p) { return __builtin_amdgcn_ds_read_tr16_b64_v4i16((LAS s16x4*)p); }
 #define XB_TMO      128
 #define XB_XCNT(j)  (256  + 64 * (j))
 #define XB_XSUB(j)  (1280 + 64 * (j))
@@ -339,11 +341,14 @@
 constexpr size_t WS_CHA = 887 * MiB;
 constexpr size_t WS_CHGL = 895 * MiB;
 constexpr size_t WS_S5END = 896 * MiB;
-constexpr size_t WS_END = 897 * MiB;
+constexpr size_t WS_X2 = 897 * MiB;
+constexpr size_t WS_END = 961 * MiB;
 constexpr int CW_BAR = 4096;
 constexpr int LDS_BYTES = 147456, LDS_MISC = 143360;
 
-struct Args { const float* in[34]; float* out; unsigned char* ws; int ph_lo, ph_hi; };
+struct Args { const float* in[34]; float* out; unsigned char* ws; int ph_lo, ph_hi; unsigned rep, pad; };
+typedef const __attribute__((address_space(4))) Args* KArgs;
+__device__ __forceinline__ KArgs kargs() { KArgs p = (KArgs)__builtin_amdgcn_kernarg_segment_ptr(); asm volatile("" : "+s"(p)); return p; }
 
 __device__ __forceinline__ int dest_row(int mode, int n) {
     if (mode == 1) return n < 4096 ? n : (n < 4112 ? n + 1024 : n - 16);
@@ -366,13 +371,13 @@
             *(v4u*)(WT + (size_t)dest_row(mode, ng) * K + k0 + 8 * c) = o; } }
     LDS_WAIT();
 }
-__device__ __forceinline__ void p0a_phase(LAS unsigned char* lds, const Args& A, int G) {
+__device__ __forceinline__ void p0a_phase(LAS unsigned char* lds, KArgs A, int G) {
     int tid_ = threadIdx.x; asm volatile("" : "+v"(tid_)); const int tid = tid_, lane = tid & 63, wave = __builtin_amdgcn_readfirstlane(tid >> 6);
-    unsigned char* ws = A.ws;
+    unsigned char* ws = A->ws;
     {
         LAS float* cact = (LAS float*)lds;
         LAS float* red = (LAS float*)(lds + 32768);
-        const float* c = A.in[1]; const float* ada_w = A.in[2]; const float* ada_b = A.in[3]; float* MOD = (float*)(ws + WS_MOD);
+        const float* c = A->in[1]; const float* ada_w = A->in[2]; const float* ada_b = A->in[3]; float* MOD = (float*)(ws + WS_MOD);
         for (int e = tid; e < 4 * 2048; e += 512) { const float cv = c[e]; cact[e] = cv / (1.0f + expf(-cv)); }
         __syncthreads();
         for (int it = blockIdx.x; it < 192; it += G) {
@@ -409,14 +414,14 @@
         for (int it = gw; it < NITEMS; it += NGW) {
             int r = it;
             const float* W; int K, N, mode, NB; bf16* WT;
-            if (r < 4 * I_FF) { const int l = r / I_FF; r -= l * I_FF; W = A.in[8] + (size_t)l * 2048 * DFF; K = 2048; N = DFF; mode = 2; NB = 88; WT = (bf16*)(ws + WS_WGU + l * WGU_STRIDE); }
-            else if ((r -= 4 * I_FF) < 4 * I_FF) { const int l = r / I_FF; r -= l * I_FF; W = A.in[9] + (size_t)l * 2048 * DFF; K = 2048; N = DFF; mode = 3; NB = 88; WT = (bf16*)(ws + WS_WGU + l * WGU_STRIDE); }
-            else if ((r -= 4 * I_FF) < 4 * I_FF) { const int l = r / I_FF; r -= l * I_FF; W = A.in[10] + (size_t)l * DFF * 2048; K = DFF; N = 2048; mode = 0; NB = 32; WT = (bf16*)(ws + WS_WDN + l * WDN_STRIDE); }
-            else if ((r -= 4 * I_FF) < 2 * I_ABI) { const int j = r / I_ABI; r -= j * I_ABI; W = A.in[11] + (size_t)j * 2048 * 5136; K = 2048; N = 5136; mode = 1; NB = 81; WT = (bf16*)(ws + WS_WIN + (2 * j) * WIN_STRIDE); }
-            else if ((r -= 2 * I_ABI) < 2 * I_CDI) { const int j = r / I_CDI; r -= j * I_CDI; W = A.in[26] + (size_t)j * 2048 * 6144; K = 2048; N = 6144; mode = 0; NB = 96; WT = (bf16*)(ws + WS_WIN + (2 * j + 1) * WIN_STRIDE); }
-            else if ((r -= 2 * I_CDI) < 2 * I_OUT) { const int j = r / I_OUT; r -= j * I_OUT; W = A.in[12] + (size_t)j * 2048 * 2048; K = 2048; N = 2048; mode = 0; NB = 32; WT = (bf16*)(ws + WS_WOUT + (2 * j) * WOUT_STRIDE); }
-            else if ((r -= 2 * I_OUT) < 2 * I_OUT) { const int j = r / I_OUT; r -= j * I_OUT; W = A.in[27] + (size_t)j * 2048 * 2048; K = 2048; N = 2048; mode = 0; NB = 32; WT = (bf16*)(ws + WS_WOUT + (2 * j + 1) * WOUT_STRIDE); }
-            else { r -= 2 * I_OUT; const int j = r / I_GLU; r -= j * I_GLU; W = A.in[25] + (size_t)j * 1024 * 1024; K = 1024; N = 1024; mode = 0; NB = 16; WT = (bf16*)(ws + WS_WGLU + j * WGLU_STRIDE); }
+            if (r < 4 * I_FF) { const int l = r / I_FF; r -= l * I_FF; W = A->in[8] + (size_t)l * 2048 * DFF; K = 2048; N = DFF; mode = 2; NB = 88; WT = (bf16*)(ws + WS_WGU + l * WGU_STRIDE); }
+            else if ((r -= 4 * I_FF) < 4 * I_FF) { const int l = r / I_FF; r -= l * I_FF; W = A->in[9] + (size_t)l * 2048 * DFF; K = 2048; N = DFF; mode = 3; NB = 88; WT = (bf16*)(ws + WS_WGU + l * WGU_STRIDE); }
+            else if ((r -= 4 * I_FF) < 4 * I_FF) { const int l = r / I_FF; r -= l * I_FF; W = A->in[10] + (size_t)l * DFF * 2048; K = DFF; N = 2048; mode = 0; NB = 32; WT = (bf16*)(ws + WS_WDN + l * WDN_STRIDE); }
+            else if ((r -= 4 * I_FF) < 2 * I_ABI) { const int j = r / I_ABI; r -= j * I_ABI; W = A->in[11] + (size_t)j * 2048 * 5136; K = 2048; N = 5136; mode = 1; NB = 81; WT = (bf16*)(ws + WS_WIN + (2 * j) * WIN_STRIDE); }
+            else if ((r -= 2 * I_ABI) < 2 * I_CDI) { const int j = r / I_CDI; r -= j * I_CDI; W = A->in[26] + (size_t)j * 2048 * 6144; K = 2048; N = 6144; mode = 0; NB = 96; WT = (bf16*)(ws + WS_WIN + (2 * j + 1) * WIN_STRIDE); }
+            else if ((r -= 2 * I_CDI) < 2 * I_OUT) { const int j = r / I_OUT; r -= j * I_OUT; W = A->in[12] + (size_t)j * 2048 * 2048; K = 2048; N = 2048; mode = 0; NB = 32; WT = (bf16*)(ws + WS_WOUT + (2 * j) * WOUT_STRIDE); }
+            else if ((r -= 2 * I_OUT) < 2 * I_OUT) { const int j = r / I_OUT; r -= j * I_OUT; W = A->in[27] + (size_t)j * 2048 * 2048; K = 2048; N = 2048; mode = 0; NB = 32; WT = (bf16*)(ws + WS_WOUT + (2 * j + 1) * WOUT_STRIDE); }
+            else { r -= 2 * I_OUT; const int j = r / I_GLU; r -= j * I_GLU; W = A->in[25] + (size_t)j * 1024 * 1024; K = 1024; N = 1024; mode = 0; NB = 16; WT = (bf16*)(ws + WS_WGLU + j * WGLU_STRIDE); }
             transpose_item(W, K, N, WT, mode, scr, r / NB, r % NB, lane);
         }
     }
@@ -493,6 +498,7 @@
       s1 = wave_sum(s1); s2 = wave_sum(s2); lam = expf(s1) - expf(s2) + lambda_init; }
     LAS unsigned char* K0 = lds; LAS unsigned char* K1 = lds + 17408; LAS unsigned char* VT = lds + 34816; LAS unsigned char* XCH = lds;
     LAS unsigned char* Kmine = mi ? K1 : K0;
+    const LAS unsigned char* vtr0 = VT + (4 * q4 + (l15 >> 2)) * 544 + (l15 & 3) * 8;
     const float c1 = 0.08838834764831845f * LOG2E;
     for (int u = blockIdx.x; u < 256; u += G) {
         const int b = u >> 6, h = (u >> 4) & 3, p = u & 15;
@@ -521,12 +527,7 @@
                 for (int j = 0; j < 2; ++j) { const int c = tid + 512 * j, key = c >> 4, ch = c & 15;
                     *(LAS v4u*)(K0 + key * 272 + ch * 16) = rk0[j]; *(LAS v4u*)(K1 + key * 272 + ch * 16) = rk1[j]; }
 #pragma unroll
-                for (int j = 0; j < 4; ++j) { const int c = tid + 512 * j, key = c >> 5, ch = c & 31;
-                    LAS unsigned short* vp = (LAS unsigned short*)VT + (8 * ch) * 72 + key;
-                    vp[0 * 72] = (unsigned short)(rv[j].x & 0xffffu); vp[1 * 72] = (unsigned short)(rv[j].x >> 16);
-                    vp[2 * 72] = (unsigned short)(rv[j].y & 0xffffu); vp[3 * 72] = (unsigned short)(rv[j].y >> 16);
-                    vp[4 * 72] = (unsigned short)(rv[j].z & 0xffffu); vp[5 * 72] = (unsigned short)(rv[j].z >> 16);
-                    vp[6 * 72] = (unsigned short)(rv[j].w & 0xffffu); vp[7 * 72] = (unsigned short)(rv[j].w >> 16); }
+                for (int j = 0; j < 4; ++j) { const int c = tid + 512 * j, key = c >> 5, ch = c & 31; *(LAS v4u*)(VT + key * 544 + ch * 16) = rv[j]; }
                 __syncthreads();
                 if (kt < qb) ATT_LOAD(kt + 1);
                 f32x4 s[4];
@@ -559,10 +560,10 @@
 #pragma unroll
                 for (int mt = 0; mt < 16; ++mt)
 #pragma unroll
-                    for (int ks = 0; ks < 2; ++ks) { const LAS unsigned char* vp = VT + (16 * mt + l15) * 144 + (32 * ks + 4 * q4) * 2;
-                        const v2u a0 = *(const LAS v2u*)vp, a1 = *(const LAS v2u*)(vp + 32);
-                        v4u aw; aw.x = a0.x; aw.y = a0.y; aw.z = a1.x; aw.w = a1.y;
-                        O[mt] = mfma16(__builtin_bit_cast(bf16x8, aw), pf[ks], O[mt]); }
+                    for (int ks = 0; ks < 2; ++ks) { const LAS unsigned char* vp = vtr0 + ks * 17408 + mt * 32;
+                        const s16x4 a0 = ds_tr16(vp), a1 = ds_tr16(vp + 8704);
+                        const bf16x8 av = (bf16x8){a0[0], a0[1], a0[2], a0[3], a1[0], a1[1], a1[2], a1[3]};
+                        O[mt] = mfma16(av, pf[ks], O[mt]); }
             }
 #undef ATT_LOAD
             float lt = l_part; lt += __shfl_xor(lt, 16); lt += __shfl_xor(lt, 32); const float inv = 1.0f / lt;
@@ -766,185 +767,212 @@
     s = (qd == 0) ? sp : (qd == 1) ? cp : (qd == 2) ? -sp : -cp;
     c = (qd == 0) ? cp : (qd == 1) ? -sp : (qd == 2) ? -cp : sp;
 }
-struct S5Par { float abr, abi; float bbr[16], bbi[16]; };
-__device__ __forceinline__ void s5_params(S5Par& P, const float* a_re, const float* a_im, const float* b_re, const float* b_im, const float* log_dt, int g, int lane) {
-    const float are = a_re[g * 64 + lane], aim = a_im[g * 64 + lane], dt = expf(log_dt[g]);
-    const float er = expf(are * dt); float sn, cs; sincos_cw(aim * dt, sn, cs);
-    P.abr = er * cs; P.abi = er * sn;
-    const float nr = P.abr - 1.0f, ni = P.abi, den = 1.0f / (are * are + aim * aim);
-    const float cr = (nr * are + ni * aim) * den, ci = (ni * are - nr * aim) * den;
-    const float* br = b_re + (size_t)(g * 64 + lane) * 16; const float* bi = b_im + (size_t)(g * 64 + lane) * 16;
-#pragma unroll
-    for (int c4 = 0; c4 < 4; ++c4) { const f32x4 r4 = *(const f32x4*)(br + 4 * c4), i4 = *(const f32x4*)(bi + 4 * c4);
-#pragma unroll
-        for (int j = 0; j < 4; ++j) { P.bbr[4 * c4 + j] = cr * r4[j] - ci * i4[j]; P.bbi[4 * c4 + j] = cr * i4[j] + ci * r4[j]; } }
-}
-#define S5_STEP(ubp_) do { const v4u ua = *(const LAS v4u*)(ubp_), ub2 = *(const LAS v4u*)((ubp_) + 16); float uu[16]; \
-        uu[0] = lo_bf(ua.x); uu[1] = hi_bf(ua.x); uu[2] = lo_bf(ua.y); uu[3] = hi_bf(ua.y); uu[4] = lo_bf(ua.z); uu[5] = hi_bf(ua.z); uu[6] = lo_bf(ua.w); uu[7] = hi_bf(ua.w); \
-        uu[8] = lo_bf(ub2.x); uu[9] = hi_bf(ub2.x); uu[10] = lo_bf(ub2.y); uu[11] = hi_bf(ub2.y); uu[12] = lo_bf(ub2.z); uu[13] = hi_bf(ub2.z); uu[14] = lo_bf(ub2.w); uu[15] = hi_bf(ub2.w); \
-        float br_ = 0.f, bi_ = 0.f; _Pragma("unroll") for (int c = 0; c < 16; ++c) { br_ += P.bbr[c] * uu[c]; bi_ += P.bbi[c] * uu[c]; } \
-        const float nr_ = P.abr * sr - P.abi * si + br_, ni_ = P.abr * si + P.abi * sr + bi_; sr = nr_; si = ni_; } while (0)
-__device__ __forceinline__ void s5_pass1(LAS unsigned char* lds, const bf16* PROJ, const float* a_re, const float* a_im, const float* b_re, const float* b_im, const float* log_dt,
-                                         float* S5END, int first, int nblk) {
-    int tid_ = threadIdx.x; asm volatile("" : "+v"(tid_)); const int tid = tid_, lane = tid & 63, w = __builtin_amdgcn_readfirstlane(tid >> 6);
-    LAS unsigned char* ub = lds + w * 2048;
+__device__ __forceinline__ float gelu_tanh_f(float y) { const float a = 0.7978845608028654f * (y + 0.044715f * y * y * y); const float t = 1.0f - 2.0f / (__expf(2.0f * a) + 1.0f); return 0.5f * y * (1.0f + t); }
+__device__ __forceinline__ void s5_phase(LAS unsigned char* lds, const bf16* PROJ, const float* a_re, const float* a_im, const float* b_re, const float* b_im, const float* c_re, const float* c_im,
+                                         const float* dvec, const float* log_dt, bf16* YPRE, int first, int nblk) {
+    int tid_ = threadIdx.x; asm volatile("" : "+v"(tid_)); const int tid = tid_, lane = tid & 63, w = __builtin_amdgcn_readfirstlane(tid >> 6), q4 = lane >> 4, l15 = lane & 15;
+    LAS unsigned char* UL = lds;
+    LAS float* EL = (LAS float*)(lds + 33792);
+    LAS unsigned char* S0L = lds + 67584;
+    LAS unsigned short* KTAB = (LAS unsigned short*)(lds + 84992);
+    LAS f32x2* POW = (LAS f32x2*)(lds + 33792);
+    LAS f32x2* BB = (LAS f32x2*)(lds + 42496);
+    LAS f32x2* CC = (LAS f32x2*)(lds + 50688);
     for (int bi = (int)blockIdx.x - first; bi < 256; bi += nblk) {
         const int b = bi >> 6, g = bi & 63;
-        S5Par P; s5_params(P, a_re, a_im, b_re, b_im, log_dt, g, lane);
+        const float dt = expf(log_dt[g]);
+        __syncthreads();
+        for (int e = tid; e < 17 * 64; e += 512) { const int tau = e >> 6, p = e & 63; const float zr = a_re[g * 64 + p] * dt, zi = a_im[g * 64 + p] * dt;
+            const float er = expf((float)tau * zr); float sn, cs; sincos_cw((float)tau * zi, sn, cs); POW[e] = (f32x2){er * cs, er * sn}; }
+        for (int e = tid; e < 1024; e += 512) { const int p = e >> 4;
+            const float are = a_re[g * 64 + p], aim = a_im[g * 64 + p]; const float er = expf(are * dt); float sn, cs; sincos_cw(aim * dt, sn, cs);
+            const float nr = er * cs - 1.0f, ni = er * sn, den = 1.0f / (are * are + aim * aim); const float cr = (nr * are + ni * aim) * den, ci = (ni * are - nr * aim) * den;
+            const float br = b_re[(size_t)g * 1024 + e], bim = b_im[(size_t)g * 1024 + e];
+            BB[e] = (f32x2){cr * br - ci * bim, cr * bim + ci * br};
+            CC[e] = (f32x2){c_re[(size_t)g * 1024 + e], c_im[(size_t)g * 1024 + e]}; }
+        __syncthreads();
+        for (int e = tid; e < 4096; e += 512) { const int tau = e >> 8, c = (e >> 4) & 15, cp = e & 15; float acc = (tau == 0 && c == cp) ? dvec[g * 16 + c] : 0.0f;
+#pragma unroll 4
+            for (int p = 0; p < 64; ++p) { const f32x2 cc = CC[c * 64 + p], pw = POW[tau * 64 + p], bb = BB[p * 16 + cp];
+                const float xr = cc.x * pw.x - cc.y * pw.y, xi = cc.x * pw.y + cc.y * pw.x; acc += xr * bb.x - xi * bb.y; }
+            KTAB[e] = (unsigned short)f2bf(acc); }
+        bf16x8 afA[8], afC[2][4];
+        { const int p = 8 * w + (l15 >> 1), ri = l15 & 1;
+#pragma unroll
+          for (int ks = 0; ks < 8; ++ks) { const int j = 2 * ks + (q4 >> 1), c0 = 8 * (q4 & 1); const f32x2 pw = POW[(15 - j) * 64 + p]; float v[8];
+#pragma unroll
+              for (int jj = 0; jj < 8; ++jj) { const f32x2 bb = BB[p * 16 + c0 + jj]; v[jj] = ri ? (pw.x * bb.y + pw.y * bb.x) : (pw.x * bb.x - pw.y * bb.y); }
+              v4u pk; pk.x = pk2(v[0], v[1]); pk.y = pk2(v[2], v[3]); pk.z = pk2(v[4], v[5]); pk.w = pk2(v[6], v[7]); afA[ks] = __builtin_bit_cast(bf16x8, pk); } }
+#pragma unroll
+        for (int ts = 0; ts < 2; ++ts) { const int i = ts ? 15 - w : w;
+#pragma unroll
+            for (int ks = 0; ks < 4; ++ks) { float v[8];
+#pragma unroll
+                for (int pp = 0; pp < 4; ++pp) { const int p = 16 * ks + 4 * q4 + pp; const f32x2 cc = CC[l15 * 64 + p], pw = POW[(i + 1) * 64 + p];
+                    v[2 * pp] = cc.x * pw.x - cc.y * pw.y; v[2 * pp + 1] = -(cc.x * pw.y + cc.y * pw.x); }
+                v4u pk; pk.x = pk2(v[0], v[1]); pk.y = pk2(v[2], v[3]); pk.z = pk2(v[4], v[5]); pk.w = pk2(v[6], v[7]); afC[ts][ks] = __builtin_bit_cast(bf16x8, pk); } }
+        const f32x2 a16 = POW[16 * 64 + lane];
         float sr = 0.f, si = 0.f;
-        for (int sb = 0; sb < 4; ++sb) {
-            const bf16* up = PROJ + (size_t)(b * SEQ + w * 256 + sb * 64 + lane) * PLD + 4096 + 16 * g;
-            const v4u u0 = *(const v4u*)up, u1 = *(const v4u*)(up + 8);
-            LDS_WAIT();
-            *(LAS v4u*)(ub + lane * 32) = u0; *(LAS v4u*)(ub + lane * 32 + 16) = u1;
-            LDS_WAIT();
-            for (int tt = 0; tt < 64; ++tt) { S5_STEP(ub + tt * 32); }
-        }
-        *(f32x2*)(S5END + ((size_t)(bi * 8 + w) * 64 + lane) * 2) = (f32x2){sr, si};
-    }
-}
-__device__ __forceinline__ float gelu_tanh_f(float y) { const float a = 0.7978845608028654f * (y + 0.044715f * y * y * y); const float t = 1.0f - 2.0f / (__expf(2.0f * a) + 1.0f); return 0.5f * y * (1.0f + t); }
-__device__ __forceinline__ void s5_pass2(LAS unsigned char* lds, const bf16* PROJ, const float* a_re, const float* a_im, const float* b_re, const float* b_im, const float* c_re, const float* c_im,
-                                         const float* dvec, const float* log_dt, const float* S5END, bf16* YPRE, int first, int nblk) {
-    int tid_ = threadIdx.x; asm volatile("" : "+v"(tid_)); const int tid = tid_, lane = tid & 63, w = __builtin_amdgcn_readfirstlane(tid >> 6);
-    LAS float* CL = (LAS float*)lds;
-    LAS unsigned char* ub = lds + 8192 + w * 2048;
-    LAS f32x2* SB = (LAS f32x2*)(lds + 24576 + w * 8320);
-    for (int bi = (int)blockIdx.x - first; bi < 256; bi += nblk) {
-        const int b = bi >> 6, g = bi & 63;
-        __syncthreads();
-        for (int e = tid; e < 1024; e += 512) { const int p = e >> 4, c = e & 15; CL[e * 2] = c_re[(size_t)(g * 16 + c) * 64 + p]; CL[e * 2 + 1] = c_im[(size_t)(g * 16 + c) * 64 + p]; }
-        __syncthreads();
-        S5Par P; s5_params(P, a_re, a_im, b_re, b_im, log_dt, g, lane);
-        float sr = 0.f, si = 0.f;
-        { float pr = P.abr, pi = P.abi;
-#pragma unroll
-          for (int k = 0; k < 8; ++k) { const float t = pr * pr - pi * pi; pi = 2.0f * pr * pi; pr = t; }
-          for (int i = 0; i < w; ++i) { const f32x2 e = *(const f32x2*)(S5END + ((size_t)(bi * 8 + i) * 64 + lane) * 2);
-              const float nr = sr * pr - si * pi + e.x, ni = sr * pi + si * pr + e.y; sr = nr; si = ni; } }
-        const int tq = lane >> 2, cg = lane & 3;
-        const f32x4 d4 = *(const f32x4*)(dvec + g * 16 + 4 * cg);
-        for (int sb = 0; sb < 4; ++sb) {
-            const int trow = b * SEQ + w * 256 + sb * 64;
-            { const bf16* up = PROJ + (size_t)(trow + lane) * PLD + 4096 + 16 * g; const v4u u0 = *(const v4u*)up, u1 = *(const v4u*)(up + 8);
-              LDS_WAIT(); *(LAS v4u*)(ub + lane * 32) = u0; *(LAS v4u*)(ub + lane * 32 + 16) = u1; LDS_WAIT(); }
-            for (int blk = 0; blk < 4; ++blk) {
-#pragma unroll 4
-                for (int tt = 0; tt < 16; ++tt) { S5_STEP(ub + (blk * 16 + tt) * 32); SB[tt * 65 + lane] = (f32x2){sr, si}; }
-                LDS_WAIT();
-                float y0 = 0.f, y1 = 0.f, y2 = 0.f, y3 = 0.f;
+        for (int half = 0; half < 2; ++half) {
+            __syncthreads();
+            const size_t row0 = (size_t)b * SEQ + 1024 * half;
+#pragma unroll
+            for (int k = 0; k < 4; ++k) { const int idx = tid + 512 * k, tok = idx >> 1, hf = idx & 1;
+                const v4u uv = *(const v4u*)(PROJ + (row0 + tok) * PLD + 4096 + 16 * g + 8 * hf);
+                *(LAS v4u*)(UL + (tok >> 4) * 528 + ((tok & 15) * 16 + 8 * hf) * 2) = uv; }
+            __syncthreads();
+#pragma unroll
+            for (int nt = 0; nt < 4; ++nt) { f32x4 acc = (f32x4){0.f, 0.f, 0.f, 0.f};
+#pragma unroll
+                for (int ks = 0; ks < 8; ++ks) { const bf16x8 bb = *(const LAS bf16x8*)(UL + (16 * nt + l15) * 528 + (32 * ks + 8 * q4) * 2); acc = mfma16(afA[ks], bb, acc); }
+                *(LAS f32x4*)(EL + (16 * nt + l15) * 132 + 16 * w + 4 * q4) = acc; }
+            __syncthreads();
+            if (w == 0) {
 #pragma unroll 8
-                for (int p = 0; p < 64; ++p) { const f32x2 s = SB[tq * 65 + p]; const f32x4 c0 = *(const LAS f32x4*)(CL + p * 32 + 8 * cg), c1 = *(const LAS f32x4*)(CL + p * 32 + 8 * cg + 4);
-                    y0 += c0.x * s.x - c0.y * s.y; y1 += c0.z * s.x - c0.w * s.y; y2 += c1.x * s.x - c1.y * s.y; y3 += c1.z * s.x - c1.w * s.y; }
-                const v2u uw = *(const LAS v2u*)(ub + (blk * 16 + tq) * 32 + 8 * cg);
-                y0 += d4.x * lo_bf(uw.x); y1 += d4.y * hi_bf(uw.x); y2 += d4.z * lo_bf(uw.y); y3 += d4.w * hi_bf(uw.y);
-                v2u o; o.x = pk2(gelu_tanh_f(y0), gelu_tanh_f(y1)); o.y = pk2(gelu_tanh_f(y2), gelu_tanh_f(y3));
-                *(v2u*)(YPRE + (size_t)(trow + blk * 16 + tq) * 1024 + 16 * g + 4 * cg) = o;
-                LDS_WAIT();
-            }
-        }
-    }
-}
-
+                for (int c = 0; c < 64; ++c) { *(LAS unsigned*)(S0L + c * 272 + lane * 4) = pk2(sr, si);
+                    const f32x2 e = *(const LAS f32x2*)(EL + c * 132 + 2 * lane);
+                    const float nr = a16.x * sr - a16.y * si + e.x, ni = a16.x * si + a16.y * sr + e.y; sr = nr; si = ni; }
+            }
+            __syncthreads();
+#pragma unroll
+            for (int ts = 0; ts < 2; ++ts) { const int i = ts ? 15 - w : w; const int jl = q4 >> 1, c0 = 8 * (q4 & 1);
+                bf16x8 kf[8];
+#pragma unroll
+                for (int ks = 0; ks < 8; ++ks) { const int j = 2 * ks + jl; v4u z = (v4u){0u, 0u, 0u, 0u};
+                    if (j <= i) z = *(const LAS v4u*)(KTAB + ((i - j) * 16 + l15) * 16 + c0);
+                    kf[ks] = __builtin_bit_cast(bf16x8, z); }
+#pragma unroll
+                for (int nt = 0; nt < 4; ++nt) { f32x4 acc = (f32x4){0.f, 0.f, 0.f, 0.f};
+#pragma unroll
+                    for (int ks = 0; ks < 8; ++ks) if (2 * ks <= i) { const bf16x8 bb = *(const LAS bf16x8*)(UL + (16 * nt + l15) * 528 + (32 * ks + 8 * q4) * 2); acc = mfma16(kf[ks], bb, acc); }
+#pragma unroll
+                    for (int ks = 0; ks < 4; ++ks) { const bf16x8 bb = *(const LAS bf16x8*)(S0L + (16 * nt + l15) * 272 + (32 * ks + 8 * q4) * 2); acc = mfma16(afC[ts][ks], bb, acc); }
+                    v2u o; o.x = pk2(gelu_tanh_f(acc[0]), gelu_tanh_f(acc[1])); o.y = pk2(gelu_tanh_f(acc[2]), gelu_tanh_f(acc[3]));
+                    *(v2u*)(YPRE + (row0 + 16 * (16 * nt + l15) + i) * 1024 + 16 * g + 4 * q4) = o; }
+            }
+        }
+    }
+}
+#ifndef MK_PROBE
+#define MK_PROBE 0
+#endif
 #ifndef PH_MASK
 #define PH_MASK 0xffffffffu
 #endif
 #define EN(k) (((PH_MASK) >> (k)) & 1u)
+#ifndef REP_MASK
+#define REP_MASK 0u
+#endif
+#if MK_PROBE
+#define RUN(k, ...) do { if (EN(k)) { const int nr_ = 1 + (int)((rep_mask >> (k)) & 1u); _Pragma("nounroll") for (int r_ = 0; r_ < nr_; ++r_) { __VA_ARGS__; if (r_ + 1 < nr_) xcd_barrier(bar); } } } while (0)
+#else
+#define RUN(k, ...) do { if (EN(k)) { __VA_ARGS__; } } while (0)
+#endif
+#define W_X ((float*)(ws + WS_X))
+#define W_X2 ((float*)(ws + WS_X2))
+#define W_H ((bf16*)(ws + WS_H))
+#define W_PROJ ((bf16*)(ws + WS_PROJ))
+#define W_MIX ((bf16*)(ws + WS_MIX))
+#define W_Y ((float*)(ws + WS_Y))
+#define W_HID ((bf16*)(ws + WS_HID))
+#define W_MOD ((float*)(ws + WS_MOD))
+#define W_YPRE ((bf16*)(ws + WS_YPRE))
+#define W_ODN ((float*)(ws + WS_ODN))
+#define W_CHU ((bf16*)(ws + WS_CHU))
+#define W_CHW ((bf16*)(ws + WS_CHW))
+#define W_CHQD ((bf16*)(ws + WS_CHQD))
+#define W_CHKT ((bf16*)(ws + WS_CHKT))
+#define W_CHA ((bf16*)(ws + WS_CHA))
+#define W_CHGL ((float*)(ws + WS_CHGL))
+#define W_S5END ((float*)(ws + WS_S5END))
 __global__ void __launch_bounds__(512, 2) fwd(Args args) {
     extern __shared__ __attribute__((aligned(16))) unsigned char lds_raw[];
     LAS unsigned char* lds = (LAS unsigned char*)lds_raw;
-    const int tid = threadIdx.x, G = gridDim.x;
-    unsigned char* ws = args.ws;
+    const int G = gridDim.x;
     const int lo = args.ph_lo, hi = args.ph_hi;
+#if MK_PROBE
+    const unsigned rep_mask = args.rep;
+#endif
     volatile LAS unsigned* MISC = (volatile LAS unsigned*)(lds + LDS_MISC);
-    if (tid < 8) MISC[tid] = 0u;
+    if (threadIdx.x < 8) MISC[threadIdx.x] = 0u;
     __syncthreads();
-    XcdBarrier bar; bar.bar = (unsigned*)(ws + WS_CTL) + CW_BAR; bar.x = 0; bar.st = nullptr;
-    if (hi - lo > 1) bar = xcd_barrier_post((unsigned*)(ws + WS_CTL) + CW_BAR, MISC);
+    XcdBarrier bar; bar.bar = (unsigned*)(args.ws + WS_CTL) + CW_BAR; bar.x = 0; bar.st = nullptr;
+    if (hi - lo > 1) bar = xcd_barrier_post((unsigned*)(args.ws + WS_CTL) + CW_BAR, MISC);
 #define IN(k) (lo <= (k) && (k) < hi)
 #define SEAM(k) do { if ((k) + 1 < hi) xcd_barrier(bar); } while (0)
-    float* X = (float*)(ws + WS_X); bf16* H = (bf16*)(ws + WS_H); bf16* PROJ = (bf16*)(ws + WS_PROJ); bf16* MIX = (bf16*)(ws + WS_MIX);
-    float* Y = (float*)(ws + WS_Y); bf16* HID = (bf16*)(ws + WS_HID); float* MOD = (float*)(ws + WS_MOD); bf16* YPRE = (bf16*)(ws + WS_YPRE); float* ODN = (float*)(ws + WS_ODN);
-    bf16* CHU = (bf16*)(ws + WS_CHU); bf16* CHW = (bf16*)(ws + WS_CHW); bf16* CHQD = (bf16*)(ws + WS_CHQD); bf16* CHKT = (bf16*)(ws + WS_CHKT); bf16* CHA = (bf16*)(ws + WS_CHA);
-    float* CHGL = (float*)(ws + WS_CHGL); float* S5END = (float*)(ws + WS_S5END);
-
-    if (IN(0)) { if (EN(0)) p0a_phase(lds, args, G); SEAM(0); }
-    if (IN(1)) { if (EN(1)) modulate_phase(args.in[0], MOD, 0, 2048, H, G); SEAM(1); }
+#define PH_ARGS KArgs ap = kargs(); unsigned char* ws = ap->ws; (void)ws
+
+    if (IN(0)) { PH_ARGS; RUN(0, p0a_phase(lds, ap, G)); SEAM(0); }
+    if (IN(1)) { PH_ARGS; RUN(1, modulate_phase(ap->in[0], W_MOD, 0, 2048, W_H, G)); SEAM(1); }
 
 #pragma nounroll
     for (int i = 0; i < 4; ++i) {
         const int j = i >> 1; const bool odd = (i & 1) != 0;
         int p = 2 + j * 16 + (odd ? 9 : 0);
-        const float* MODl = MOD + (size_t)i * 4 * 12288;
-        const float* Xin = (i == 0) ? args.in[0] : X;
-        if (IN(p)) {
-            pg8::Gemm g{H, (const bf16*)(ws + WS_WIN + i * WIN_STRIDE), MTOK, odd ? NIN_O : NIN_E, DM}; pg8::StaticOrder S; S.init(MTOK, g.N, G, (int)blockIdx.x);
-            pg8::EpiB16 E{PROJ, PLD};
-            if (EN(2)) pg8::gemm_phase<pg8::EpiB16, pg8::StaticOrder, true, true>(lds, g, S, E);
+        if (IN(p)) { PH_ARGS;
+            pg8::Gemm g{W_H, (const bf16*)(ws + WS_WIN + i * WIN_STRIDE), MTOK, odd ? NIN_O : NIN_E, DM}; pg8::StaticOrder S; S.init(MTOK, g.N, G, (int)blockIdx.x);
+            pg8::EpiB16 E{W_PROJ, PLD};
+            RUN(2, pg8::gemm_phase<pg8::EpiB16, pg8::StaticOrder, true, true>(lds, g, S, E));
             SEAM(p);
         }
         ++p;
         if (!odd) {
-            const float* a_re = args.in[17] + (size_t)j * 4096; const float* a_im = args.in[18] + (size_t)j * 4096;
-            const float* b_re = args.in[19] + (size_t)j * 65536; const float* b_im = args.in[20] + (size_t)j * 65536;
-            const float* c_re = args.in[21] + (size_t)j * 65536; const float* c_im = args.in[22] + (size_t)j * 65536;
-            const float* s5d = args.in[23] + (size_t)j * 1024; const float* log_dt = args.in[24] + (size_t)j * 64;
-            if (IN(p)) {
-                if (EN(3)) dn_prep_phase(lds, PROJ, args.in[13] + (size_t)j * 4 * 3072, args.in[14] + j * 8, args.in[15] + j * 8, CHU, CHW, CHQD, CHKT, CHA, CHGL, G);
-                if (EN(4)) s5_pass1(lds, PROJ, a_re, a_im, b_re, b_im, log_dt, S5END, 0, G);
+            if (IN(p)) { PH_ARGS;
+                RUN(3, dn_prep_phase(lds, W_PROJ, ap->in[13] + (size_t)j * 4 * 3072, ap->in[14] + j * 8, ap->in[15] + j * 8, W_CHU, W_CHW, W_CHQD, W_CHKT, W_CHA, W_CHGL, G));
                 SEAM(p);
             }
             ++p;
-            if (IN(p)) {
+            if (IN(p)) { PH_ARGS;
                 const int first = (G >= 256) ? 128 : 0;
-                if (EN(5)) if ((int)blockIdx.x < 128 || first == 0) dn_scan_phase(lds, CHU, CHW, CHQD, CHKT, CHA, CHGL, ODN, (first == 0) ? G : 128);
-                if (EN(6)) if ((int)blockIdx.x >= first) s5_pass2(lds, PROJ, a_re, a_im, b_re, b_im, c_re, c_im, s5d, log_dt, S5END, YPRE, first, G - first);
+                RUN(5, if ((int)blockIdx.x < 128 || first == 0) dn_scan_phase(lds, W_CHU, W_CHW, W_CHQD, W_CHKT, W_CHA, W_CHGL, W_ODN, (first == 0) ? G : 128));
+                RUN(6, if ((int)blockIdx.x >= first) s5_phase(lds, W_PROJ, ap->in[17] + (size_t)j * 4096, ap->in[18] + (size_t)j * 4096, ap->in[19] + (size_t)j * 65536, ap->in[20] + (size_t)j * 65536,
+                                                              ap->in[21] + (size_t)j * 65536, ap->in[22] + (size_t)j * 65536, ap->in[23] + (size_t)j * 1024, ap->in[24] + (size_t)j * 64, W_YPRE, first, G - first));
                 SEAM(p);
             }
             ++p;
-            if (IN(p)) {
-                pg8::Gemm g{YPRE, (const bf16*)(ws + WS_WGLU + j * WGLU_STRIDE), MTOK, 1024, 1024}; pg8::StaticOrder S; S.init(MTOK, 1024, G, (int)blockIdx.x);
-                pg8::EpiGlu E{YPRE, 1024, MIX, DM, 1024};
-                if (EN(7)) pg8::gemm_phase<pg8::EpiGlu, pg8::StaticOrder, true, true>(lds, g, S, E);
-                if (EN(8)) dn_gate_phase(ODN, PROJ, args.in[16] + j * 128, MIX, G);
+            if (IN(p)) { PH_ARGS;
+                pg8::Gemm g{W_YPRE, (const bf16*)(ws + WS_WGLU + j * WGLU_STRIDE), MTOK, 1024, 1024}; pg8::StaticOrder S; S.init(MTOK, 1024, G, (int)blockIdx.x);
+                pg8::EpiGlu E{W_YPRE, 1024, W_MIX, DM, 1024};
+                RUN(7, pg8::gemm_phase<pg8::EpiGlu, pg8::StaticOrder, true, true>(lds, g, S, E));
+                RUN(8, dn_gate_phase(W_ODN, W_PROJ, ap->in[16] + j * 128, W_MIX, G));
                 SEAM(p);
             }
             ++p;
         } else {
-            if (IN(p)) {
-                if (EN(9)) shortconv_phase(PROJ, args.in[28] + (size_t)j * 3 * 1024, MIX, G);
+            if (IN(p)) { PH_ARGS;
+                RUN(9, shortconv_phase(W_PROJ, ap->in[28] + (size_t)j * 3 * 1024, W_MIX, G));
                 const float lambda_init = (i == 1) ? 0.35550906759277307f : 0.55605818415556050f;
-                if (EN(10)) attn_phase(lds, PROJ, MIX, args.in[29] + j * 128, args.in[30] + j * 128, args.in[31] + j * 128, args.in[32] + j * 128, args.in[33] + j * 256, lambda_init, G);
+                RUN(10, attn_phase(lds, W_PROJ, W_MIX, ap->in[29] + j * 128, ap->in[30] + j * 128, ap->in[31] + j * 128, ap->in[32] + j * 128, ap->in[33] + j * 256, lambda_init, G));
                 SEAM(p);
             }
             ++p;
         }
-        if (IN(p)) {
-            pg8::Gemm g{MIX, (const bf16*)(ws + WS_WOUT + i * WOUT_STRIDE), MTOK, DM, DM}; pg8::StaticOrder S; S.init(MTOK, DM, G, (int)blockIdx.x);
-            pg8::EpiF32o E{Y, DM};
-            if (EN(11)) pg8::gemm_phase<pg8::EpiF32o, pg8::StaticOrder, true, true>(lds, g, S, E);
+        if (IN(p)) { PH_ARGS;
+            pg8::Gemm g{W_MIX, (const bf16*)(ws + WS_WOUT + i * WOUT_STRIDE), MTOK, DM, DM}; pg8::StaticOrder S; S.init(MTOK, DM, G, (int)blockIdx.x);
+            pg8::EpiF32o E{W_Y, DM};
+            RUN(11, pg8::gemm_phase<pg8::EpiF32o, pg8::StaticOrder, true, true>(lds, g, S, E));
             SEAM(p);
         }
         ++p;
-        if (IN(p)) { if (EN(12)) ln_phase(Xin, Y, X, H, MODl + 4096, args.in[4] + i * DM, args.in[5] + i * DM, MODl, 6144, 8192, G); SEAM(p); }
+        if (IN(p)) { PH_ARGS; const float* MODl = W_MOD + (size_t)i * 4 * 12288;
+            RUN(12, ln_phase((i == 0) ? ap->in[0] : W_X, W_Y, W_X2, W_H, MODl + 4096, ap->in[4] + i * DM, ap->in[5] + i * DM, MODl, 6144, 8192, G)); SEAM(p); }
         ++p;
-        if (IN(p)) {
-            pg8::Gemm g{H, (const bf16*)(ws + WS_WGU + i * WGU_STRIDE), MTOK, 2 * DFF, DM}; pg8::StaticOrder S; S.init(MTOK, 2 * DFF, G, (int)blockIdx.x);
-            pg8::EpiSwiGlu E{HID, DFF};
-            if (EN(13)) pg8::gemm_phase<pg8::EpiSwiGlu, pg8::StaticOrder, true, true>(lds, g, S, E);
+        if (IN(p)) { PH_ARGS;
+            pg8::Gemm g{W_H, (const bf16*)(ws + WS_WGU + i * WGU_STRIDE), MTOK, 2 * DFF, DM}; pg8::StaticOrder S; S.init(MTOK, 2 * DFF, G, (int)blockIdx.x);
+            pg8::EpiSwiGlu E{W_HID, DFF};
+            RUN(13, pg8::gemm_phase<pg8::EpiSwiGlu, pg8::StaticOrder, true, true>(lds, g, S, E));
             SEAM(p);
         }
         ++p;
-        if (IN(p)) {
-            pg8::Gemm g{HID, (const bf16*)(ws + WS_WDN + i * WDN_STRIDE), MTOK, DM, DFF}; pg8::StaticOrder S; S.init(MTOK, DM, G, (int)blockIdx.x);
-            pg8::EpiF32o E{Y, DM};
-            if (EN(14)) pg8::gemm_phase<pg8::EpiF32o, pg8::StaticOrder, true, true>(lds, g, S, E);
+        if (IN(p)) { PH_ARGS;
+            pg8::Gemm g{W_HID, (const bf16*)(ws + WS_WDN + i * WDN_STRIDE), MTOK, DM, DFF}; pg8::StaticOrder S; S.init(MTOK, DM, G, (int)blockIdx.x);
+            pg8::EpiF32o E{W_Y, DM};
+            RUN(14, pg8::gemm_phase<pg8::EpiF32o, pg8::StaticOrder, true, true>(lds, g, S, E));
             SEAM(p);
         }
         ++p;
-        if (IN(p)) {
-            if (EN(15)) { if (i < 3) ln_phase(X, Y, X, H, MODl + 10240, args.in[6] + i * DM, args.in[7] + i * DM, MODl + 4 * 12288, 0, 2048, G);
-            else ln_phase(X, Y, args.out, H, MODl + 10240, args.in[6] + i * DM, args.in[7] + i * DM, nullptr, 0, 0, G); }
+        if (IN(p)) { PH_ARGS; const float* MODl = W_MOD + (size_t)i * 4 * 12288;
+            RUN(15, ln_phase(W_X2, W_Y, (i < 3) ? W_X : ap->out, W_H, MODl + 10240, ap->in[6] + i * DM, ap->in[7] + i * DM, (i < 3) ? MODl + 4 * 12288 : nullptr, 0, 2048, G));
             SEAM(p);
         }
         ++p;
@@ -970,7 +998,7 @@
     if (hipMemsetAsync((char*)d_ws + WS_CTL, 0, CTL_ZERO_BYTES, stream) != hipSuccess) { fprintf(stderr, "kernel_launch: memset failed\n"); return; }
     Args a{};
     for (int i = 0; i < 34; ++i) a.in[i] = (const float*)d_in[i];
-    a.out = (float*)d_out; a.ws = (unsigned char*)d_ws;
+    a.out = (float*)d_out; a.ws = (unsigned char*)d_ws; a.rep = REP_MASK; a.pad = 0u;
 #if MK_MULTI
     for (int p = 0; p < NPH; ++p) { a.ph_lo = p; a.ph_hi = p + 1; hipLaunchKernelGGL(fwd, dim3(grid), dim3(512), LDS_BYTES, stream, a); }
 #else
```

After: 4.686 ms. 14.3% less time.
